# Kernel optimization log

Hardware: AMD Instinct MI355X
Metric: run time of the kernel (lower is better)

The kernel has to match this reference:

```python
"""One inference step of a chunk-causal hybrid streaming encoder (1 layer).

Each layer is a single post-norm (DeepNorm) mixer sub-layer with parallel head
groups. One combined input projection produces, for every branch, its input and
a SiLU gate path:
  pooling branch (Mamba-style widened PoolFormer multi-scale pooling, 4 channel
  groups, trailing windows 2/4/8/16) and differential-attention branch (6 heads,
  two softmax maps per head, chunk-causal block mask, NoPE). Gated branch outputs
  are concatenated and mapped by one output projection:
  x <- LayerNorm(alpha * x + W_out [silu(g_pool) * pool(u), silu(g_attn) * diffattn(q,k,v)]).

Inputs:
  x_prompt   (BATCH, SEQ, D_MODEL)        first chunks of BATCH new streams, positions 0..SEQ-1
  x_sample   (DEC_BATCH, DEC_SEQ, D_MODEL) next frames of DEC_BATCH running streams,
                                            positions PAST_LEN..PAST_LEN+DEC_SEQ-1
  cache_k    (DEPTH, DEC_BATCH, PAST_LEN, N_HEADS, 2*HEAD_DIM)  cached [k1|k2] rows
  cache_v    (DEPTH, DEC_BATCH, PAST_LEN, N_HEADS, V_DIM)       cached value rows
  state_pool (DEPTH, DEC_BATCH, POOL_HIST, POOL_WIDTH)          last 15 pooling-branch input rows
  weights (leading DEPTH axis): w_in, pool_w, pool_b, pool_scale, lambda_q1, lambda_k1,
  lambda_q2, lambda_k2, subln_g, w_out, ln_g, ln_b

Output tuple:
  y_prompt        (BATCH, SEQ, D_MODEL)
  y_sample        (DEC_BATCH, DEC_SEQ, D_MODEL)
  k_prompt        (DEPTH, BATCH, SEQ, N_HEADS, 2*HEAD_DIM)
  v_prompt        (DEPTH, BATCH, SEQ, N_HEADS, V_DIM)
  pool_prompt     (DEPTH, BATCH, POOL_HIST, POOL_WIDTH)
  k_sample        (DEPTH, DEC_BATCH, DEC_SEQ, N_HEADS, 2*HEAD_DIM)
  v_sample        (DEPTH, DEC_BATCH, DEC_SEQ, N_HEADS, V_DIM)
  pool_sample     (DEPTH, DEC_BATCH, POOL_HIST, POOL_WIDTH)
"""
import math
import jax, jax.numpy as jnp
from jax import lax

D_MODEL = 1024
BATCH = 2
SEQ = 16384
DEPTH = 1
DEC_BATCH = 8
DEC_SEQ = 32
PAST_LEN = 1024

CHUNK = 64
Q_BLOCK = 128
POOL_WINDOWS = (2, 4, 8, 16)
POOL_GROUPS = len(POOL_WINDOWS)
POOL_WIDTH = D_MODEL // 4
POOL_GROUP_DIM = POOL_WIDTH // POOL_GROUPS
POOL_HIST = max(POOL_WINDOWS) - 1
ATTN_WIDTH = D_MODEL - POOL_WIDTH
HEAD_DIM = 64
V_DIM = 2 * HEAD_DIM
N_HEADS = ATTN_WIDTH // V_DIM
MIX_WIDTH = POOL_WIDTH + ATTN_WIDTH
IN_WIDTH = 2 * POOL_WIDTH + 4 * ATTN_WIDTH
IN_SPLITS = (POOL_WIDTH, 2 * POOL_WIDTH, 2 * POOL_WIDTH + ATTN_WIDTH,
             2 * POOL_WIDTH + 2 * ATTN_WIDTH, 2 * POOL_WIDTH + 3 * ATTN_WIDTH)
ATTN_SCALE = HEAD_DIM ** -0.5
DEEPNORM_ALPHA = (2.0 * DEPTH) ** 0.25
DEEPNORM_BETA = (8.0 * DEPTH) ** -0.25
LN_EPS = 1e-5
SUBLN_EPS = 1e-5


def _lambda_init(layer_idx):
    return 0.8 - 0.6 * math.exp(-0.3 * layer_idx)


def _pool_mixer(u, hist, n_valid_hist, pool_w, pool_b, pool_scale):
    """Multi-scale trailing mean pooling minus identity, per-group linear, per-channel scale.
    u: (B, T, POOL_WIDTH); hist: (B, POOL_HIST, POOL_WIDTH) preceding rows (zeros if none)."""
    f32 = jnp.float32
    B, T, P = u.shape
    ext = jnp.concatenate([hist.astype(f32), u.astype(f32)], axis=1)
    cs = jnp.concatenate([jnp.zeros((B, 1, P), f32), jnp.cumsum(ext, axis=1)], axis=1)
    end = cs[:, POOL_HIST + 1:POOL_HIST + 1 + T]
    t = jnp.arange(T)
    outs = []
    for g, w in enumerate(POOL_WINDOWS):
        lo, hi = g * POOL_GROUP_DIM, (g + 1) * POOL_GROUP_DIM
        start = cs[:, POOL_HIST + 1 - w:POOL_HIST + 1 - w + T, lo:hi]
        cnt = jnp.minimum(w, n_valid_hist + t + 1).astype(f32)
        outs.append((end[..., lo:hi] - start) / cnt[None, :, None])
    pooled = jnp.concatenate(outs, axis=-1) - u.astype(f32)
    pg = pooled.reshape(B, T, POOL_GROUPS, POOL_GROUP_DIM)
    mixed = jnp.einsum("btgc,gcd->btgd", pg, pool_w.astype(f32)) + pool_b.astype(f32)
    return mixed.reshape(B, T, P) * pool_scale.astype(f32)


def _diff_attend(q, k, v, q_pos, k_pos, lam, lam_init, subln_g):
    """Differential attention with block-causal chunk mask.
    q: (B,Tq,H,2,Dh), k: (B,Tk,H,2,Dh), v: (B,Tk,H,V) -> (B,Tq,H,V) float32."""
    f32 = jnp.float32
    s = jnp.einsum("bqhcd,bkhcd->bhcqk", q.astype(f32), k.astype(f32)) * ATTN_SCALE
    visible = (k_pos[None, :] // CHUNK) <= (q_pos[:, None] // CHUNK)
    s = jnp.where(visible[None, None, None], s, -jnp.inf)
    p = jax.nn.softmax(s, axis=-1)
    a = p[:, :, 0] - lam * p[:, :, 1]
    o = jnp.einsum("bhqk,bkhv->bqhv", a, v.astype(f32))
    o = o * lax.rsqrt(jnp.mean(o * o, axis=-1, keepdims=True) + SUBLN_EPS)
    return o * subln_g.astype(f32) * (1.0 - lam_init)


def _prompt_attention(q, k, v, lam, lam_init, subln_g):
    """Sweep 128-query blocks over all SEQ keys (chunk mask applied per block)."""
    B, S = q.shape[:2]
    nblk = S // Q_BLOCK
    qb = q.reshape(B, nblk, Q_BLOCK, N_HEADS, 2, HEAD_DIM).transpose(1, 0, 2, 3, 4, 5)
    k_pos = jnp.arange(S)

    def one_block(args):
        q_blk, i = args
        q_pos = i * Q_BLOCK + jnp.arange(Q_BLOCK)
        return _diff_attend(q_blk, k, v, q_pos, k_pos, lam, lam_init, subln_g)

    o = lax.map(one_block, (qb, jnp.arange(nblk)))
    return o.transpose(1, 0, 2, 3, 4).reshape(B, S, N_HEADS, V_DIM)


def _layer(x, pool_hist, n_valid_hist, k_past, v_past, blocked, lam_init,
           w_in, pool_w, pool_b, pool_scale, lq1, lk1, lq2, lk2, subln_g, w_out, ln_g, ln_b):
    f32 = jnp.float32
    B, T, _ = x.shape
    proj = jnp.einsum("btd,de->bte", x, w_in)
    u, g_pool, q, k, v, g_attn = jnp.split(proj, IN_SPLITS, axis=-1)

    pool_out = _pool_mixer(u, pool_hist, n_valid_hist, pool_w, pool_b, pool_scale)

    q = q.reshape(B, T, N_HEADS, 2, HEAD_DIM)
    k_rows = k.reshape(B, T, N_HEADS, 2 * HEAD_DIM)
    v_rows = v.reshape(B, T, N_HEADS, V_DIM)
    lam = (jnp.exp(jnp.sum(lq1.astype(f32) * lk1.astype(f32)))
           - jnp.exp(jnp.sum(lq2.astype(f32) * lk2.astype(f32))) + lam_init)
    if blocked:
        attn = _prompt_attention(q, k_rows.reshape(B, T, N_HEADS, 2, HEAD_DIM), v_rows,
                                 lam, lam_init, subln_g)
    else:
        pos0 = k_past.shape[1]
        k_all = jnp.concatenate([k_past.astype(k_rows.dtype), k_rows], axis=1)
        v_all = jnp.concatenate([v_past.astype(v_rows.dtype), v_rows], axis=1)
        attn = _diff_attend(q, k_all.reshape(B, pos0 + T, N_HEADS, 2, HEAD_DIM), v_all,
                            pos0 + jnp.arange(T), jnp.arange(pos0 + T), lam, lam_init, subln_g)

    mixed = jnp.concatenate([jax.nn.silu(g_pool.astype(f32)) * pool_out,
                             jax.nn.silu(g_attn.astype(f32)) * attn.reshape(B, T, ATTN_WIDTH)],
                            axis=-1)
    out = jnp.einsum("bte,ed->btd", mixed, w_out.astype(f32))

    z = DEEPNORM_ALPHA * x.astype(f32) + out
    mu = jnp.mean(z, axis=-1, keepdims=True)
    var = jnp.mean(jnp.square(z - mu), axis=-1, keepdims=True)
    y = (z - mu) * lax.rsqrt(var + LN_EPS) * ln_g.astype(f32) + ln_b.astype(f32)

    new_pool = jnp.concatenate([pool_hist.astype(u.dtype), u], axis=1)[:, -POOL_HIST:]
    return y.astype(x.dtype), k_rows, v_rows, new_pool


def setup_inputs(seed: int = 0) -> dict:
    key = jax.random.key(seed)
    ks = jax.random.split(key, 20)
    f32 = jnp.float32
    nrm = lambda k, s: jax.random.normal(k, s, f32)
    return {
        "x_prompt": nrm(ks[0], (BATCH, SEQ, D_MODEL)),
        "x_sample": nrm(ks[1], (DEC_BATCH, DEC_SEQ, D_MODEL)),
        "cache_k": nrm(ks[2], (DEPTH, DEC_BATCH, PAST_LEN, N_HEADS, 2 * HEAD_DIM)),
        "cache_v": nrm(ks[3], (DEPTH, DEC_BATCH, PAST_LEN, N_HEADS, V_DIM)),
        "state_pool": nrm(ks[4], (DEPTH, DEC_BATCH, POOL_HIST, POOL_WIDTH)),
        "w_in": nrm(ks[5], (DEPTH, D_MODEL, IN_WIDTH)) * D_MODEL ** -0.5,
        "pool_w": nrm(ks[6], (DEPTH, POOL_GROUPS, POOL_GROUP_DIM, POOL_GROUP_DIM)) * POOL_GROUP_DIM ** -0.5,
        "pool_b": 0.01 * nrm(ks[7], (DEPTH, POOL_GROUPS, POOL_GROUP_DIM)),
        "pool_scale": 1.0 + 0.1 * nrm(ks[8], (DEPTH, POOL_WIDTH)),
        "lambda_q1": 0.1 * nrm(ks[9], (DEPTH, HEAD_DIM)),
        "lambda_k1": 0.1 * nrm(ks[10], (DEPTH, HEAD_DIM)),
        "lambda_q2": 0.1 * nrm(ks[11], (DEPTH, HEAD_DIM)),
        "lambda_k2": 0.1 * nrm(ks[12], (DEPTH, HEAD_DIM)),
        "subln_g": 1.0 + 0.01 * nrm(ks[13], (DEPTH, V_DIM)),
        "w_out": nrm(ks[14], (DEPTH, MIX_WIDTH, D_MODEL)) * (MIX_WIDTH ** -0.5) * DEEPNORM_BETA,
        "ln_g": 1.0 + 0.01 * nrm(ks[15], (DEPTH, D_MODEL)),
        "ln_b": 0.01 * nrm(ks[16], (DEPTH, D_MODEL)),
    }


def reference(x_prompt, x_sample, cache_k, cache_v, state_pool,
              w_in, pool_w, pool_b, pool_scale, lambda_q1, lambda_k1, lambda_q2, lambda_k2,
              subln_g, w_out, ln_g, ln_b):
    yp, ys = x_prompt, x_sample
    kp_l, vp_l, pp_l, ks_l, vs_l, ps_l = [], [], [], [], [], []
    n_valid_sample = min(PAST_LEN, POOL_HIST)
    for l in range(DEPTH):
        lam_init = _lambda_init(l)
        params = (w_in[l], pool_w[l], pool_b[l], pool_scale[l], lambda_q1[l], lambda_k1[l],
                  lambda_q2[l], lambda_k2[l], subln_g[l], w_out[l], ln_g[l], ln_b[l])
        zero_hist = jnp.zeros((yp.shape[0], POOL_HIST, POOL_WIDTH), yp.dtype)
        yp, kp, vp, pp = _layer(yp, zero_hist, 0, None, None, True, lam_init, *params)
        ys, kn, vn, pn = _layer(ys, state_pool[l], n_valid_sample, cache_k[l], cache_v[l],
                                False, lam_init, *params)
        kp_l.append(kp); vp_l.append(vp); pp_l.append(pp)
        ks_l.append(kn); vs_l.append(vn); ps_l.append(pn)
    k_prompt = jnp.stack(kp_l)
    v_prompt = jnp.stack(vp_l)
    pool_prompt = jnp.stack(pp_l)
    k_sample = jnp.stack(ks_l)
    v_sample = jnp.stack(vs_l)
    pool_sample = jnp.stack(ps_l)
    return (yp, ys, k_prompt, v_prompt, pool_prompt, k_sample, v_sample, pool_sample)
```

## Files before the change

kernel.hip:

```cpp
#include <hip/hip_runtime.h>
#include <hip/hip_cooperative_groups.h>
#include <cstdio>
#include <cstdint>
namespace cg = cooperative_groups;

typedef short bf16x8 __attribute__((ext_vector_type(8)));
typedef float f32x16 __attribute__((ext_vector_type(16)));
typedef float f32x4 __attribute__((ext_vector_type(4)));
typedef float f32x2 __attribute__((ext_vector_type(2)));
typedef __bf16 bf16x2_t __attribute__((ext_vector_type(2)));
typedef unsigned u32x4 __attribute__((ext_vector_type(4)));
typedef unsigned u32x2 __attribute__((ext_vector_type(2)));
typedef unsigned short u16;

#define MFMA32(a, b, c) __builtin_amdgcn_mfma_f32_32x32x16_bf16((a), (b), (c), 0, 0, 0)
#define DI __device__ __forceinline__

constexpr int NP = 32768, NS = 256, NT = NP + NS;
constexpr int INW = 3584, SEQ = 16384, SKV = 1088;
constexpr int LDS_BYTES = 147456;
constexpr int LDS_SLOT = 147440;
constexpr int XOFF = 73728;

constexpr size_t WS_CTRL = 0;
constexpr size_t WS_XB = 4096;
constexpr size_t WS_WTIN = WS_XB + (size_t)NT * 1024 * 2;
constexpr size_t WS_WTOUT = WS_WTIN + (size_t)INW * 1024 * 2;
constexpr size_t WS_PWT = WS_WTOUT + (size_t)1024 * 1024 * 2;
constexpr size_t WS_U = WS_PWT + 32768;
constexpr size_t WS_GP = WS_U + (size_t)NT * 256 * 4;
constexpr size_t WS_QB = WS_GP + (size_t)NT * 256 * 4;
constexpr size_t WS_KB = WS_QB + (size_t)NT * 768 * 2;
constexpr size_t WS_KBS = WS_KB + (size_t)NP * 768 * 2;
constexpr size_t WS_VT = WS_KBS + (size_t)8 * SKV * 768 * 2;
constexpr size_t WS_VTS = WS_VT + (size_t)12 * 128 * SEQ * 2;
constexpr size_t WS_GA = WS_VTS + (size_t)48 * 128 * SKV * 2;
constexpr size_t WS_MIX = WS_GA + (size_t)NT * 768 * 2;
constexpr size_t WS_END = WS_MIX + (size_t)NT * 1024 * 2;

constexpr size_t O_YP = 0, O_KP = 33816576, O_VP = 58982400, O_PP = 84148224, O_KS = 84155904, O_VS = 84352512, O_PS = 84549120;

constexpr float QSCALE = 0.125f * 1.4426950408889634f;
constexpr float DN_ALPHA = 1.189207115002721f;

struct Params {
    const float* x_prompt; const float* x_sample; const float* cache_k; const float* cache_v; const float* state_pool;
    const float* w_in; const float* pool_w; const float* pool_b; const float* pool_scale;
    const float* lq1; const float* lk1; const float* lq2; const float* lk2; const float* subln_g;
    const float* w_out; const float* ln_g; const float* ln_b;
    float* out; unsigned char* ws;
};

extern __shared__ __attribute__((aligned(16))) unsigned char smem[];

DI unsigned pk(float lo, float hi) { f32x2 v = {lo, hi}; bf16x2_t b = __builtin_convertvector(v, bf16x2_t); return __builtin_bit_cast(unsigned, b); }
DI u16 bf1(float x) { __bf16 b = (__bf16)x; return __builtin_bit_cast(u16, b); }
DI float bf_lo(unsigned w) { return __uint_as_float(w << 16); }
DI float bf_hi(unsigned w) { return __uint_as_float(w & 0xffff0000u); }
DI float silu(float v) { return v / (1.0f + __expf(-v)); }
DI float wave_sum(float v) {
#pragma unroll
    for (int o = 32; o > 0; o >>= 1) v += __shfl_xor(v, o);
    return v;
}
typedef __amdgpu_buffer_rsrc_t rsrc_t;
DI rsrc_t mkrsrc(const void* p) { return __builtin_amdgcn_make_buffer_rsrc((void*)p, 0, 0x7fffffff, 0x00020000); }
DI u32x4 bload(rsrc_t rs, unsigned voff, unsigned soff) { return __builtin_amdgcn_raw_buffer_load_b128(rs, voff, soff, 0); }
#define LAUNDER(x) asm volatile("" : "+v"(x))
DI int perm16(int s) { return (s & ~12) | ((s & 4) << 1) | ((s & 8) >> 1); }

DI void phase0(const Params& p, int tid) {
    const size_t g0 = (size_t)blockIdx.x * 512 + tid, gs = (size_t)gridDim.x * 512;
    unsigned char* ws = p.ws;
    if (g0 == 0) { unsigned* c = (unsigned*)(ws + WS_CTRL); c[0] = 0u; c[1] = 0u; }
    {
        u16* xb = (u16*)(ws + WS_XB);
        for (size_t i = g0; i < (size_t)NT * 128; i += gs) {
            const size_t e = i * 8;
            const float* s = e < (size_t)NP * 1024 ? p.x_prompt + e : p.x_sample + (e - (size_t)NP * 1024);
            const f32x4 a = *(const f32x4*)s, b = *(const f32x4*)(s + 4);
            u32x4 w; w.x = pk(a.x, a.y); w.y = pk(a.z, a.w); w.z = pk(b.x, b.y); w.w = pk(b.z, b.w);
            *(u32x4*)(xb + e) = w;
        }
    }
    {
        u16* wt = (u16*)(ws + WS_WTIN);
        for (size_t i = g0; i < (size_t)INW * 128; i += gs) {
            const int n = (int)(i % INW), k8 = (int)(i / INW);
            const float* s = p.w_in + (size_t)k8 * 8 * INW + n;
            float v[8];
#pragma unroll
            for (int j = 0; j < 8; ++j) v[j] = s[(size_t)j * INW];
            u32x4 w; w.x = pk(v[0], v[1]); w.y = pk(v[2], v[3]); w.z = pk(v[4], v[5]); w.w = pk(v[6], v[7]);
            *(u32x4*)(wt + (size_t)n * 1024 + k8 * 8) = w;
        }
    }
    {
        u16* wt = (u16*)(ws + WS_WTOUT);
        for (size_t i = g0; i < (size_t)1024 * 128; i += gs) {
            const int n = (int)(i & 1023), k8 = (int)(i >> 10);
            const float* s = p.w_out + (size_t)k8 * 8 * 1024 + n;
            float v[8];
#pragma unroll
            for (int j = 0; j < 8; ++j) v[j] = s[(size_t)j * 1024];
            u32x4 w; w.x = pk(v[0], v[1]); w.y = pk(v[2], v[3]); w.z = pk(v[4], v[5]); w.w = pk(v[6], v[7]);
            *(u32x4*)(wt + (size_t)n * 1024 + k8 * 8) = w;
        }
    }
    {
        u16* pw = (u16*)(ws + WS_PWT);
        for (size_t i = g0; i < 16384; i += gs) {
            const int g = (int)(i >> 12), d = (int)((i >> 6) & 63), c = (int)(i & 63);
            pw[i] = bf1(p.pool_w[g * 4096 + c * 64 + d]);
        }
    }
    {
        u16* kb = (u16*)(ws + WS_KBS);
        for (size_t i = g0; i < (size_t)8 * 1024 * 96; i += gs) {
            const size_t e = i * 8; const int b = (int)(e / (1024 * 768)); const int rem = (int)(e % (1024 * 768));
            const float* s = p.cache_k + e;
            const f32x4 a = *(const f32x4*)s, c = *(const f32x4*)(s + 4);
            u32x4 w; w.x = pk(a.x, a.y); w.y = pk(a.z, a.w); w.z = pk(c.x, c.y); w.w = pk(c.z, c.w);
            *(u32x4*)(kb + (size_t)b * SKV * 768 + rem) = w;
        }
        for (size_t i = g0; i < (size_t)8 * 32 * 96; i += gs) {
            const int e = (int)i * 8; const int b = e / (32 * 768), rem = e % (32 * 768);
            u32x4 z = {0u, 0u, 0u, 0u};
            *(u32x4*)(kb + ((size_t)b * SKV + 1056) * 768 + rem) = z;
        }
    }
    {
        u16* vt = (u16*)(ws + WS_VTS);
        for (size_t i = g0; i < (size_t)48 * 64 * 128; i += gs) {
            const int d = (int)(i & 127), s16 = (int)((i >> 7) & 63), bh = (int)(i >> 13), b = bh / 6, h = bh % 6;
            const float* s = p.cache_v + ((size_t)(b * 1024 + s16 * 16) * 6 + h) * 128 + d;
            float v[16];
#pragma unroll
            for (int j = 0; j < 16; ++j) v[j] = s[(size_t)j * 768];
            u32x4 w0, w1;
            w0.x = pk(v[0], v[1]); w0.y = pk(v[2], v[3]); w0.z = pk(v[8], v[9]); w0.w = pk(v[10], v[11]);
            w1.x = pk(v[4], v[5]); w1.y = pk(v[6], v[7]); w1.z = pk(v[12], v[13]); w1.w = pk(v[14], v[15]);
            u16* dst = vt + ((size_t)bh * 128 + d) * SKV + s16 * 16;
            *(u32x4*)dst = w0; *(u32x4*)(dst + 8) = w1;
        }
        for (size_t i = g0; i < (size_t)48 * 128 * 4; i += gs) {
            u32x4 z = {0u, 0u, 0u, 0u};
            *(u32x4*)(vt + (i >> 2) * SKV + 1056 + (i & 3) * 8) = z;
        }
    }
}

template <int MB, int NB>
DI void mma_ktile(int aoff, int boff, int r, int hh, f32x16 (&acc)[MB][NB]) {
    const int sw = (r >> 1) & 7;
#pragma unroll
    for (int ks = 0; ks < 4; ++ks) {
        const int co = ((2 * ks + hh) ^ sw) << 4;
        bf16x8 a[MB], b[NB];
#pragma unroll
        for (int mb = 0; mb < MB; ++mb) a[mb] = *(const bf16x8*)(smem + aoff + (mb * 32 + r) * 128 + co);
#pragma unroll
        for (int nb = 0; nb < NB; ++nb) b[nb] = *(const bf16x8*)(smem + boff + (nb * 32 + r) * 128 + co);
#pragma unroll
        for (int mb = 0; mb < MB; ++mb)
#pragma unroll
            for (int nb = 0; nb < NB; ++nb) acc[mb][nb] = MFMA32(a[mb], b[nb], acc[mb][nb]);
    }
}

DI void phase1(const Params& p, int tid) {
    const int lane = tid & 63, w = tid >> 6, r = lane & 31, hh = lane >> 5, wm = w >> 2, wn = w & 3;
    unsigned char* ws = p.ws;
    const u16* xb = (const u16*)(ws + WS_XB); const u16* wt = (const u16*)(ws + WS_WTIN);
    const int lrow = tid >> 3, lch = tid & 7;
    const int ldst = lrow * 128 + ((lch ^ ((lrow >> 1) & 7)) << 4);
    const unsigned voff = (unsigned)(lrow * 2048 + lch * 16);
    for (int u = blockIdx.x; u < 129 * 14; u += gridDim.x) {
        const int pm = u / 14, pn = u % 14;
        const rsrc_t ag = mkrsrc((const unsigned char*)xb + (size_t)pm * 256 * 2048);
        const rsrc_t bg = mkrsrc((const unsigned char*)wt + (size_t)pn * 256 * 2048);
        f32x16 acc[4][2];
#pragma unroll
        for (int a = 0; a < 4; ++a)
#pragma unroll
            for (int b = 0; b < 2; ++b)
#pragma unroll
                for (int i = 0; i < 16; ++i) acc[a][b][i] = 0.f;
        u32x4 ra[4], rb[4];
#pragma unroll
        for (int i = 0; i < 4; ++i) { ra[i] = bload(ag, voff, i * 131072); rb[i] = bload(bg, voff, i * 131072); }
#pragma unroll
        for (int i = 0; i < 4; ++i) { *(u32x4*)(smem + ldst + i * 8192) = ra[i]; *(u32x4*)(smem + 32768 + ldst + i * 8192) = rb[i]; }
        __syncthreads();
        for (int kt = 0; kt < 16; ++kt) {
            const int cur = (kt & 1) * 65536, nxt = 65536 - cur;
            if (kt < 15) {
#pragma unroll
                for (int i = 0; i < 4; ++i) { ra[i] = bload(ag, voff, (kt + 1) * 128 + i * 131072); rb[i] = bload(bg, voff, (kt + 1) * 128 + i * 131072); }
            }
            mma_ktile<4, 2>(cur + wm * 16384, cur + 32768 + wn * 8192, r, hh, acc);
            if (kt < 15) {
#pragma unroll
                for (int i = 0; i < 4; ++i) { *(u32x4*)(smem + nxt + ldst + i * 8192) = ra[i]; *(u32x4*)(smem + nxt + 32768 + ldst + i * 8192) = rb[i]; }
            }
            __syncthreads();
        }
        int rbase = pm * 256 + wm * 128 + 4 * hh, ct0 = wn * 64 + r;
        LAUNDER(rbase); LAUNDER(ct0);
        const bool smp = (pm == 128);
        float* out = p.out;
        if (pn == 0) {
            float* U = (float*)(ws + WS_U);
#pragma unroll
            for (int mb = 0; mb < 4; ++mb)
#pragma unroll
                for (int i = 0; i < 16; ++i) {
                    const int R = rbase + mb * 32 + (i & 3) + 8 * (i >> 2);
#pragma unroll
                    for (int nb = 0; nb < 2; ++nb) {
                        const int col = ct0 + nb * 32; const float v = acc[mb][nb][i];
                        U[(size_t)R * 256 + col] = v;
                        if (!smp) { const int t = R & 16383; if (t >= 16369) out[O_PP + (size_t)((R >> 14) * 15 + (t - 16369)) * 256 + col] = v; }
                        else { const int rs = R - NP, t = rs & 31; if (t >= 17) out[O_PS + (size_t)((rs >> 5) * 15 + (t - 17)) * 256 + col] = v; }
                    }
                }
        } else if (pn == 1) {
            float* G = (float*)(ws + WS_GP);
#pragma unroll
            for (int mb = 0; mb < 4; ++mb)
#pragma unroll
                for (int i = 0; i < 16; ++i) {
                    const int R = rbase + mb * 32 + (i & 3) + 8 * (i >> 2);
#pragma unroll
                    for (int nb = 0; nb < 2; ++nb) G[(size_t)R * 256 + ct0 + nb * 32] = silu(acc[mb][nb][i]);
                }
        } else if (pn < 5) {
            u16* Q = (u16*)(ws + WS_QB) + (pn - 2) * 256 + ct0;
#pragma unroll
            for (int mb = 0; mb < 4; ++mb)
#pragma unroll
                for (int i = 0; i < 16; ++i) {
                    const int R = rbase + mb * 32 + (i & 3) + 8 * (i >> 2);
#pragma unroll
                    for (int nb = 0; nb < 2; ++nb) Q[(size_t)R * 768 + nb * 32] = bf1(acc[mb][nb][i] * QSCALE);
                }
        } else if (pn < 8) {
            const int cc0 = (pn - 5) * 256 + ct0;
            u16* KB = (u16*)(ws + WS_KB); u16* KS = (u16*)(ws + WS_KBS);
#pragma unroll
            for (int mb = 0; mb < 4; ++mb)
#pragma unroll
                for (int i = 0; i < 16; ++i) {
                    const int R = rbase + mb * 32 + (i & 3) + 8 * (i >> 2);
#pragma unroll
                    for (int nb = 0; nb < 2; ++nb) {
                        const int cc = cc0 + nb * 32; const float v = acc[mb][nb][i];
                        if (!smp) { out[O_KP + (size_t)R * 768 + cc] = v; KB[(size_t)R * 768 + cc] = bf1(v); }
                        else { const int rs = R - NP; out[O_KS + (size_t)rs * 768 + cc] = v; KS[((size_t)(rs >> 5) * SKV + 1024 + (rs & 31)) * 768 + cc] = bf1(v); }
                    }
                }
        } else if (pn < 11) {
            const int cc0 = (pn - 8) * 256 + ct0;
            u16* VT = (u16*)(ws + WS_VT); u16* VS = (u16*)(ws + WS_VTS);
#pragma unroll
            for (int mb = 0; mb < 4; ++mb)
#pragma unroll
                for (int nb = 0; nb < 2; ++nb) {
                    const int cc = cc0 + nb * 32, h = cc >> 7, d = cc & 127;
#pragma unroll
                    for (int j4 = 0; j4 < 4; ++j4) {
                        const int R0 = rbase + mb * 32 + 8 * j4;
                        const float v0 = acc[mb][nb][4 * j4], v1 = acc[mb][nb][4 * j4 + 1], v2 = acc[mb][nb][4 * j4 + 2], v3 = acc[mb][nb][4 * j4 + 3];
                        u32x2 pkd; pkd.x = pk(v0, v1); pkd.y = pk(v2, v3);
                        if (!smp) {
                            float* o = out + O_VP + (size_t)R0 * 768 + cc; o[0] = v0; o[768] = v1; o[1536] = v2; o[2304] = v3;
                            const int b = R0 >> 14, s = R0 & 16383;
                            *(u32x2*)(VT + ((size_t)(b * 6 + h) * 128 + d) * SEQ + perm16(s)) = pkd;
                        } else {
                            const int rs = R0 - NP;
                            float* o = out + O_VS + (size_t)rs * 768 + cc; o[0] = v0; o[768] = v1; o[1536] = v2; o[2304] = v3;
                            *(u32x2*)(VS + ((size_t)((rs >> 5) * 6 + h) * 128 + d) * SKV + 1024 + perm16(rs & 31)) = pkd;
                        }
                    }
                }
        } else {
            u16* G = (u16*)(ws + WS_GA) + (pn - 11) * 256 + ct0;
#pragma unroll
            for (int mb = 0; mb < 4; ++mb)
#pragma unroll
                for (int i = 0; i < 16; ++i) {
                    const int R = rbase + mb * 32 + (i & 3) + 8 * (i >> 2);
#pragma unroll
                    for (int nb = 0; nb < 2; ++nb) G[(size_t)R * 768 + nb * 32] = bf1(silu(acc[mb][nb][i]));
                }
        }
    }
}

DI void attn_unit(const Params& p, int tid, int qtok0, int h, const u16* kbase, const u16* vbase, int vstride, int ntiles, bool sample, float lam) {
    const int lane = tid & 63, w = tid >> 6, r = lane & 31, hh = lane >> 5, pair = w >> 1, cm = w & 1;
    unsigned char* ws = p.ws;
    int ntw = sample ? (pair == 0 ? ntiles : 0) : (ntiles - 1 + (pair >> 1));
    ntw = __builtin_amdgcn_readfirstlane(ntw);
    bf16x8 Qf[4];
    {
        const u16* qrow = (const u16*)(ws + WS_QB) + (size_t)(qtok0 + pair * 32 + r) * 768 + h * 128 + cm * 64 + hh * 8;
#pragma unroll
        for (int ks = 0; ks < 4; ++ks) {
            if (ntw > 0) Qf[ks] = *(const bf16x8*)(qrow + ks * 16);
            else Qf[ks] = (bf16x8){0, 0, 0, 0, 0, 0, 0, 0};
        }
    }
    f32x16 O[4];
#pragma unroll
    for (int d = 0; d < 4; ++d)
#pragma unroll
        for (int i = 0; i < 16; ++i) O[d][i] = 0.f;
    float m = -1e30f, l = 0.f;

    const int krow = tid >> 4, kch = tid & 15;
    const int kdst = krow * 256 + ((kch ^ (krow & 15)) << 4);
    const rsrc_t kg = mkrsrc(kbase);
    const unsigned kvo = (unsigned)(krow * 1536 + kch * 16);
    const int vrow = tid >> 3, vch = tid & 7;
    const int vdst = 16384 + vrow * 128 + ((vch ^ ((vrow >> 1) & 7)) << 4);
    const rsrc_t vg = mkrsrc(vbase);
    const unsigned vvo = (unsigned)(vrow * vstride * 2 + vch * 16);
    const unsigned vstep = 128u * (unsigned)vstride;
    u32x4 rk[2], rv[2];
#pragma unroll
    for (int i = 0; i < 2; ++i) { rk[i] = bload(kg, kvo, i * 49152); rv[i] = bload(vg, vvo, i * vstep); }
#pragma unroll
    for (int i = 0; i < 2; ++i) { *(u32x4*)(smem + kdst + i * 8192) = rk[i]; *(u32x4*)(smem + vdst + i * 8192) = rv[i]; }
    __syncthreads();
    const int ksw = r & 15, vsw = (r >> 1) & 7;
    for (int t = 0; t < ntiles; ++t) {
        const int cur = (t & 1) * 32768, nxt = 32768 - cur;
        if (t + 1 < ntiles) {
#pragma unroll
            for (int i = 0; i < 2; ++i) { rk[i] = bload(kg, kvo, ((t + 1) * 64 + i * 32) * 1536); rv[i] = bload(vg, vvo, (t + 1) * 128 + i * vstep); }
        }
        if (t < ntw) {
            f32x16 S0, S1;
#pragma unroll
            for (int i = 0; i < 16; ++i) { S0[i] = 0.f; S1[i] = 0.f; }
            const int kro = cur + r * 256;
#pragma unroll
            for (int ks = 0; ks < 4; ++ks) {
                const int co = ((cm * 8 + ks * 2 + hh) ^ ksw) << 4;
                const bf16x8 a0 = *(const bf16x8*)(smem + kro + co);
                const bf16x8 a1 = *(const bf16x8*)(smem + kro + 8192 + co);
                S0 = MFMA32(a0, Qf[ks], S0); S1 = MFMA32(a1, Qf[ks], S1);
            }
            if (sample && t == ntiles - 1) {
#pragma unroll
                for (int i = 0; i < 16; ++i) S1[i] = -INFINITY;
            }
            float mx = S0[0];
#pragma unroll
            for (int i = 1; i < 16; ++i) mx = fmaxf(mx, S0[i]);
#pragma unroll
            for (int i = 0; i < 16; ++i) mx = fmaxf(mx, S1[i]);
            mx = fmaxf(mx, __shfl_xor(mx, 32));
            if (__any(mx > m + 8.0f)) {
                const float mn = fmaxf(m, mx);
                const float alpha = __builtin_amdgcn_exp2f(m - mn);
#pragma unroll
                for (int d = 0; d < 4; ++d) O[d] *= alpha;
                l *= alpha; m = mn;
            }
            float ls = 0.f;
#pragma unroll
            for (int i = 0; i < 16; ++i) { S0[i] = __builtin_amdgcn_exp2f(S0[i] - m); S1[i] = __builtin_amdgcn_exp2f(S1[i] - m); ls += S0[i] + S1[i]; }
            l += ls;
            bf16x8 Pf[4];
            {
                u32x4 q;
                q.x = pk(S0[0], S0[1]); q.y = pk(S0[2], S0[3]); q.z = pk(S0[4], S0[5]); q.w = pk(S0[6], S0[7]); Pf[0] = __builtin_bit_cast(bf16x8, q);
                q.x = pk(S0[8], S0[9]); q.y = pk(S0[10], S0[11]); q.z = pk(S0[12], S0[13]); q.w = pk(S0[14], S0[15]); Pf[1] = __builtin_bit_cast(bf16x8, q);
                q.x = pk(S1[0], S1[1]); q.y = pk(S1[2], S1[3]); q.z = pk(S1[4], S1[5]); q.w = pk(S1[6], S1[7]); Pf[2] = __builtin_bit_cast(bf16x8, q);
                q.x = pk(S1[8], S1[9]); q.y = pk(S1[10], S1[11]); q.z = pk(S1[12], S1[13]); q.w = pk(S1[14], S1[15]); Pf[3] = __builtin_bit_cast(bf16x8, q);
            }
            const int vro = cur + 16384 + r * 128;
#pragma unroll
            for (int kk = 0; kk < 4; ++kk) {
                const int co = ((2 * kk + hh) ^ vsw) << 4;
#pragma unroll
                for (int d = 0; d < 4; ++d) {
                    const bf16x8 v = *(const bf16x8*)(smem + vro + d * 4096 + co);
                    O[d] = MFMA32(v, Pf[kk], O[d]);
                }
            }
        }
        if (t + 1 < ntiles) {
#pragma unroll
            for (int i = 0; i < 2; ++i) { *(u32x4*)(smem + nxt + kdst + i * 8192) = rk[i]; *(u32x4*)(smem + nxt + vdst + i * 8192) = rv[i]; }
        }
        __syncthreads();
    }
    const float lt = l + __shfl_xor(l, 32);
    const float inv = 1.0f / lt;
    int xo = XOFF + pair * 16384 + lane * 4;
    LAUNDER(xo);
    if (cm == 1 && ntw > 0) {
        const float sc = lam * inv;
#pragma unroll
        for (int d = 0; d < 4; ++d)
#pragma unroll
            for (int i = 0; i < 16; ++i) *(float*)(smem + xo + (d * 16 + i) * 256) = O[d][i] * sc;
    }
    __syncthreads();
    if (cm == 0 && ntw > 0) {
        float ss = 0.f;
#pragma unroll
        for (int d = 0; d < 4; ++d)
#pragma unroll
            for (int i = 0; i < 16; ++i) { const float v = O[d][i] * inv - *(const float*)(smem + xo + (d * 16 + i) * 256); O[d][i] = v; ss += v * v; }
        asm volatile("" ::: "memory");
        ss += __shfl_xor(ss, 32);
        const float rstd = rsqrtf(ss * (1.0f / 128.0f) + 1e-5f) * 0.8f;
        int tok = qtok0 + pair * 32 + r, hh4 = 4 * hh;
        LAUNDER(tok); LAUNDER(hh4);
        const u16* ga = (const u16*)(ws + WS_GA) + (size_t)tok * 768 + h * 128;
        u16* mo = (u16*)(ws + WS_MIX) + (size_t)tok * 1024 + 256 + h * 128;
#pragma unroll
        for (int d = 0; d < 4; ++d)
#pragma unroll
            for (int j4 = 0; j4 < 4; ++j4) {
                const int d0 = d * 32 + 8 * j4 + hh4;
                const u32x2 g = *(const u32x2*)(ga + d0);
                const f32x4 sg = *(const f32x4*)(p.subln_g + d0);
                const float v0 = O[d][4 * j4] * rstd * sg.x * bf_lo(g.x), v1 = O[d][4 * j4 + 1] * rstd * sg.y * bf_hi(g.x);
                const float v2 = O[d][4 * j4 + 2] * rstd * sg.z * bf_lo(g.y), v3 = O[d][4 * j4 + 3] * rstd * sg.w * bf_hi(g.y);
                u32x2 o; o.x = pk(v0, v1); o.y = pk(v2, v3);
                *(u32x2*)(mo + d0) = o;
                if (j4 & 1) asm volatile("" ::: "memory");
            }
    }
}

DI void pool_unit(const Params& p, int tid, int pu) {
    const int lane = tid & 63, w = tid >> 6, r = lane & 31, hh = lane >> 5;
    unsigned char* ws = p.ws;
    const float* U = (const float*)(ws + WS_U);
    const int tok0 = pu * 32; const bool smp = tok0 >= NP;
    float* E = (float*)smem;
    u16* PA = (u16*)(smem + 49152);
#pragma unroll 1
    for (int i = tid; i < 47 * 64; i += 512) {
        const int row = i >> 6, c4 = (i & 63) * 4; f32x4 v;
        if (row < 15) {
            if (smp) v = *(const f32x4*)(p.state_pool + ((size_t)((tok0 - NP) >> 5) * 15 + row) * 256 + c4);
            else if ((tok0 & 16383) == 0) v = (f32x4){0.f, 0.f, 0.f, 0.f};
            else v = *(const f32x4*)(U + (size_t)(tok0 - 15 + row) * 256 + c4);
        } else v = *(const f32x4*)(U + (size_t)(tok0 + row - 15) * 256 + c4);
        *(f32x4*)(E + row * 256 + c4) = v;
    }
    __syncthreads();
    {
        const int c = tid & 255, th = tid >> 8, g = c >> 6, wdw = 2 << g, tin0 = tok0 & 16383;
#pragma unroll 1
        for (int tt = 0; tt < 16; ++tt) {
            const int t = th * 16 + tt; float s = 0.f;
#pragma unroll 2
            for (int i = 0; i < wdw; ++i) s += E[(15 + t - i) * 256 + c];
            const int cnt = smp ? wdw : min(wdw, tin0 + t + 1);
            const float pooled = s / (float)cnt - E[(15 + t) * 256 + c];
            PA[t * 264 + c] = bf1(pooled);
        }
    }
    __syncthreads();
    {
        const int g = w >> 1, nb = w & 1;
        const u16* pw = (const u16*)(ws + WS_PWT) + (size_t)(g * 64 + nb * 32 + r) * 64 + hh * 8;
        f32x16 acc;
#pragma unroll
        for (int i = 0; i < 16; ++i) acc[i] = 0.f;
#pragma unroll
        for (int ks = 0; ks < 4; ++ks) {
            const bf16x8 a = *(const bf16x8*)(PA + r * 264 + g * 64 + ks * 16 + hh * 8);
            const bf16x8 b = *(const bf16x8*)(pw + ks * 16);
            acc = MFMA32(a, b, acc);
        }
        const int col = g * 64 + nb * 32 + r; const float pb = p.pool_b[col], ps = p.pool_scale[col];
        const float* G = (const float*)(ws + WS_GP); u16* mo = (u16*)(ws + WS_MIX);
#pragma unroll
        for (int i = 0; i < 16; ++i) {
            const int tok = tok0 + (i & 3) + 8 * (i >> 2) + 4 * hh;
            mo[(size_t)tok * 1024 + col] = bf1((acc[i] + pb) * ps * G[(size_t)tok * 256 + col]);
        }
    }
    __syncthreads();
}

DI void phase2(const Params& p, int tid) {
    unsigned char* ws = p.ws;
    const int lane = tid & 63;
    const float sa = wave_sum(p.lq1[lane] * p.lk1[lane]), sb = wave_sum(p.lq2[lane] * p.lk2[lane]);
    const float lam = __expf(sa) - __expf(sb) + 0.2f;
    const u16* KB = (const u16*)(ws + WS_KB); const u16* VT = (const u16*)(ws + WS_VT);
    for (int pi = blockIdx.x; pi < 768; pi += gridDim.x) {
        int bh, j;
        if (gridDim.x == 256) { const int xcd = blockIdx.x & 7, slot = blockIdx.x >> 3, rnd = pi >> 8; bh = rnd * 4 + (xcd & 3); j = slot + 32 * (xcd >> 2); }
        else { bh = pi >> 6; j = pi & 63; }
        const int b = bh / 6, h = bh % 6;
        for (int half = 0; half < 2; ++half) {
            const int qb = half == 0 ? 127 - j : j;
            attn_unit(p, tid, b * SEQ + qb * 128, h, KB + (size_t)b * SEQ * 768 + h * 128, VT + (size_t)bh * 128 * SEQ, SEQ, 2 * qb + 2, false, lam);
        }
    }
    unsigned* ctrl = (unsigned*)(ws + WS_CTRL);
    const u16* KS = (const u16*)(ws + WS_KBS); const u16* VS = (const u16*)(ws + WS_VTS);
    for (;;) {
        if (tid == 0) *(volatile int*)(smem + LDS_SLOT) = (int)atomicAdd(ctrl, 1u);
        __syncthreads();
        const int u = *(volatile int*)(smem + LDS_SLOT);
        __syncthreads();
        if (u >= 48 + 1032) break;
        if (u < 48) {
            const int b = u / 6, h = u % 6;
            attn_unit(p, tid, NP + b * 32, h, KS + (size_t)b * SKV * 768 + h * 128, VS + (size_t)u * 128 * SKV, SKV, 17, true, lam);
        } else pool_unit(p, tid, u - 48);
    }
}

constexpr int STG3 = 73728;
template <int HF>
DI void p3_half(f32x16 (&acc)[2][2], u32x4& ra, u32x4 (&rb)[8], rsrc_t ag, rsrc_t bg, unsigned voff, int ldst, int w, int r, int hh) {
#pragma unroll 2
    for (int kt = 0; kt < 16; ++kt) {
        const int cur = (kt & 1) * STG3, nxt = STG3 - cur;
        const bool more = (HF == 0) || (kt < 15);
        if (more) {
            const int n = HF * 16 + kt + 1, nkt = n & 15, nhf = n >> 4;
            ra = bload(ag, voff, nkt * 128);
#pragma unroll
            for (int i = 0; i < 8; ++i) rb[i] = bload(bg, voff, (nhf * 512 + i * 64) * 2048 + nkt * 128);
        }
        mma_ktile<2, 2>(cur, cur + 8192 + w * 8192, r, hh, acc);
        if (more) {
            *(u32x4*)(smem + nxt + ldst) = ra;
#pragma unroll
            for (int i = 0; i < 8; ++i) *(u32x4*)(smem + nxt + 8192 + ldst + i * 8192) = rb[i];
        }
        __syncthreads();
    }
}

DI void phase3(const Params& p, int tid) {
    const int lane = tid & 63, w = tid >> 6, r = lane & 31, hh = lane >> 5;
    unsigned char* ws = p.ws;
    const u16* mix = (const u16*)(ws + WS_MIX); const u16* wt = (const u16*)(ws + WS_WTOUT);
    const int lrow = tid >> 3, lch = tid & 7;
    const int ldst = lrow * 128 + ((lch ^ ((lrow >> 1) & 7)) << 4);
    const unsigned voff = (unsigned)(lrow * 2048 + lch * 16);
    for (int um = blockIdx.x; um < NT / 64; um += gridDim.x) {
        const int row0 = um * 64;
        const rsrc_t ag = mkrsrc((const unsigned char*)mix + (size_t)row0 * 2048);
        const rsrc_t bg = mkrsrc(wt);
        f32x16 acc0[2][2], acc1[2][2];
#pragma unroll
        for (int a = 0; a < 2; ++a)
#pragma unroll
            for (int b = 0; b < 2; ++b)
#pragma unroll
                for (int i = 0; i < 16; ++i) { acc0[a][b][i] = 0.f; acc1[a][b][i] = 0.f; }
        u32x4 ra, rb[8];
        ra = bload(ag, voff, 0);
#pragma unroll
        for (int i = 0; i < 8; ++i) rb[i] = bload(bg, voff, i * 131072);
        *(u32x4*)(smem + ldst) = ra;
#pragma unroll
        for (int i = 0; i < 8; ++i) *(u32x4*)(smem + 8192 + ldst + i * 8192) = rb[i];
        __syncthreads();
        p3_half<0>(acc0, ra, rb, ag, bg, voff, ldst, w, r, hh);
        p3_half<1>(acc1, ra, rb, ag, bg, voff, ldst, w, r, hh);
        float* T = (float*)smem;
#pragma unroll
        for (int mbs = 0; mbs < 2; ++mbs) {
            int tb = (4 * hh * 1024 + w * 64 + r) * 4;
            LAUNDER(tb);
#pragma unroll
            for (int nb = 0; nb < 2; ++nb)
#pragma unroll
                for (int i = 0; i < 16; ++i) {
                    const int o = ((i & 3) + 8 * (i >> 2)) * 4096 + nb * 128;
                    *(float*)(smem + tb + o) = acc0[mbs][nb][i]; *(float*)(smem + tb + o + 2048) = acc1[mbs][nb][i];
                }
            __syncthreads();
#pragma unroll 1
            for (int rr = 0; rr < 4; ++rr) {
                int rl = w * 4 + rr; LAUNDER(rl);
                const int R = row0 + mbs * 32 + rl;
                const float* xr = R < NP ? p.x_prompt + (size_t)R * 1024 : p.x_sample + (size_t)(R - NP) * 1024;
                f32x4 z[4]; float s = 0.f;
#pragma unroll
                for (int j = 0; j < 4; ++j) {
                    const int col = j * 256 + lane * 4;
                    const f32x4 o = *(const f32x4*)(T + rl * 1024 + col), xv = *(const f32x4*)(xr + col);
                    z[j] = xv * DN_ALPHA + o; s += (z[j].x + z[j].y) + (z[j].z + z[j].w);
                }
                const float mu = wave_sum(s) * (1.0f / 1024.0f);
                float q = 0.f;
#pragma unroll
                for (int j = 0; j < 4; ++j) { const f32x4 d = z[j] - mu; q += (d.x * d.x + d.y * d.y) + (d.z * d.z + d.w * d.w); }
                const float rstd = rsqrtf(wave_sum(q) * (1.0f / 1024.0f) + 1e-5f);
                float* yo = p.out + O_YP + (size_t)R * 1024;
#pragma unroll
                for (int j = 0; j < 4; ++j) {
                    const int col = j * 256 + lane * 4;
                    const f32x4 g = *(const f32x4*)(p.ln_g + col), bb = *(const f32x4*)(p.ln_b + col);
                    *(f32x4*)(yo + col) = (z[j] - mu) * rstd * g + bb;
                }
            }
            __syncthreads();
        }
    }
}

__global__ void __launch_bounds__(512) fwd_kernel(Params p) {
    cg::grid_group grid = cg::this_grid();
    const int tid = threadIdx.x;
    phase0(p, tid);
    grid.sync();
    phase1(p, tid);
    grid.sync();
    phase2(p, tid);
    grid.sync();
    phase3(p, tid);
}

extern "C" void kernel_launch(void* const* d_in, const int* in_sizes, int n_in, void* d_out, int out_size, void* d_ws, size_t ws_size, hipStream_t stream) {
    static int grid = 0;
    if (grid == 0) {
        if (n_in != 17 || ws_size < WS_END) { fprintf(stderr, "kernel_launch: unexpected n_in %d / ws_size %zu (need %zu)\n", n_in, ws_size, (size_t)WS_END); grid = -1; return; }
        int dev = 0, cus = 0, per_cu = 0;
        hipGetDevice(&dev);
        hipDeviceGetAttribute(&cus, hipDeviceAttributeMultiprocessorCount, dev);
        if (hipFuncSetAttribute((const void*)fwd_kernel, hipFuncAttributeMaxDynamicSharedMemorySize, LDS_BYTES) != hipSuccess) { fprintf(stderr, "kernel_launch: hipFuncSetAttribute failed\n"); grid = -1; return; }
        if (hipOccupancyMaxActiveBlocksPerMultiprocessor(&per_cu, (const void*)fwd_kernel, 512, LDS_BYTES) != hipSuccess || per_cu < 1) { fprintf(stderr, "kernel_launch: occupancy query gave %d\n", per_cu); per_cu = 1; }
        (void)hipGetLastError();
        grid = cus * per_cu;
        fprintf(stderr, "kernel_launch: grid %d (cus %d x %d)\n", grid, cus, per_cu);
    }
    if (grid < 0) return;
    Params p{};
    p.x_prompt = (const float*)d_in[0]; p.x_sample = (const float*)d_in[1]; p.cache_k = (const float*)d_in[2]; p.cache_v = (const float*)d_in[3]; p.state_pool = (const float*)d_in[4];
    p.w_in = (const float*)d_in[5]; p.pool_w = (const float*)d_in[6]; p.pool_b = (const float*)d_in[7]; p.pool_scale = (const float*)d_in[8];
    p.lq1 = (const float*)d_in[9]; p.lk1 = (const float*)d_in[10]; p.lq2 = (const float*)d_in[11]; p.lk2 = (const float*)d_in[12]; p.subln_g = (const float*)d_in[13];
    p.w_out = (const float*)d_in[14]; p.ln_g = (const float*)d_in[15]; p.ln_b = (const float*)d_in[16];
    p.out = (float*)d_out; p.ws = (unsigned char*)d_ws;
    void* args[] = {&p};
    hipError_t e = hipLaunchCooperativeKernel((const void*)fwd_kernel, dim3(grid), dim3(512), args, LDS_BYTES, stream);
    if (e != hipSuccess) fprintf(stderr, "kernel_launch: cooperative launch failed: %s (grid %d)\n", hipGetErrorString(e), grid);
}
```

Before: 2.335 ms.

## Replace GEMM phases with pipelined 256x256 MFMA engine and split LayerNorm epilogue

Replaces the phase1 input-projection and phase3 output-projection GEMMs with a new 256x256-tile GEMM engine. The engine uses direct global-to-LDS loads, 16x16x32 MFMAs, XCD-aware tile ordering and a hand-scheduled double-buffered pipeline. The output projection now writes the residual sum plus per-row partial sums, and a separate pass after a new barrier finishes the LayerNorm. The one-pass variance it uses can lose precision. The cooperative grid.sync calls are replaced by custom atomic counter barriers, zeroed by a host memset each launch, and the fp32-to-bf16 conversion loops in phase0 are unrolled four-wide for more loads in flight.

```diff
diff --git a/kernel.hip b/kernel.hip
--- a/kernel.hip
+++ b/kernel.hip
@@ -36,7 +36,8 @@
 constexpr size_t WS_VTS = WS_VT + (size_t)12 * 128 * SEQ * 2;
 constexpr size_t WS_GA = WS_VTS + (size_t)48 * 128 * SKV * 2;
 constexpr size_t WS_MIX = WS_GA + (size_t)NT * 768 * 2;
-constexpr size_t WS_END = WS_MIX + (size_t)NT * 1024 * 2;
+constexpr size_t WS_ST = WS_MIX + (size_t)NT * 1024 * 2;
+constexpr size_t WS_END = WS_ST + (size_t)NT * 16 * 8;
 
 constexpr size_t O_YP = 0, O_KP = 33816576, O_VP = 58982400, O_PP = 84148224, O_KS = 84155904, O_VS = 84352512, O_PS = 84549120;
 
@@ -69,18 +70,42 @@
 #define LAUNDER(x) asm volatile("" : "+v"(x))
 DI int perm16(int s) { return (s & ~12) | ((s & 4) << 1) | ((s & 8) >> 1); }
 
+DI void grid_barrier(unsigned* cnt) {
+    __syncthreads();
+    if (threadIdx.x == 0) {
+        __builtin_amdgcn_fence(__ATOMIC_RELEASE, "agent");
+        __hip_atomic_fetch_add(cnt, 1u, __ATOMIC_RELAXED, __HIP_MEMORY_SCOPE_AGENT);
+        const unsigned want = gridDim.x;
+        while (__hip_atomic_load(cnt, __ATOMIC_RELAXED, __HIP_MEMORY_SCOPE_AGENT) < want) __builtin_amdgcn_s_sleep(2);
+        __builtin_amdgcn_fence(__ATOMIC_ACQUIRE, "agent");
+    }
+    __syncthreads();
+}
 DI void phase0(const Params& p, int tid) {
     const size_t g0 = (size_t)blockIdx.x * 512 + tid, gs = (size_t)gridDim.x * 512;
     unsigned char* ws = p.ws;
-    if (g0 == 0) { unsigned* c = (unsigned*)(ws + WS_CTRL); c[0] = 0u; c[1] = 0u; }
     {
         u16* xb = (u16*)(ws + WS_XB);
-        for (size_t i = g0; i < (size_t)NT * 128; i += gs) {
-            const size_t e = i * 8;
-            const float* s = e < (size_t)NP * 1024 ? p.x_prompt + e : p.x_sample + (e - (size_t)NP * 1024);
-            const f32x4 a = *(const f32x4*)s, b = *(const f32x4*)(s + 4);
-            u32x4 w; w.x = pk(a.x, a.y); w.y = pk(a.z, a.w); w.z = pk(b.x, b.y); w.w = pk(b.z, b.w);
-            *(u32x4*)(xb + e) = w;
+        const size_t N = (size_t)NT * 128;
+        for (size_t i0 = g0; i0 < N; i0 += 4 * gs) {
+            f32x4 a[4], b[4];
+#pragma unroll
+            for (int u = 0; u < 4; ++u) {
+                const size_t i = i0 + u * gs;
+                if (i < N) {
+                    const size_t e = i * 8;
+                    const float* s = e < (size_t)NP * 1024 ? p.x_prompt + e : p.x_sample + (e - (size_t)NP * 1024);
+                    a[u] = *(const f32x4*)s; b[u] = *(const f32x4*)(s + 4);
+                }
+            }
+#pragma unroll
+            for (int u = 0; u < 4; ++u) {
+                const size_t i = i0 + u * gs;
+                if (i < N) {
+                    u32x4 w; w.x = pk(a[u].x, a[u].y); w.y = pk(a[u].z, a[u].w); w.z = pk(b[u].x, b[u].y); w.w = pk(b[u].z, b[u].w);
+                    *(u32x4*)(xb + i * 8) = w;
+                }
+            }
         }
     }
     {
@@ -116,12 +141,20 @@
     }
     {
         u16* kb = (u16*)(ws + WS_KBS);
-        for (size_t i = g0; i < (size_t)8 * 1024 * 96; i += gs) {
-            const size_t e = i * 8; const int b = (int)(e / (1024 * 768)); const int rem = (int)(e % (1024 * 768));
-            const float* s = p.cache_k + e;
-            const f32x4 a = *(const f32x4*)s, c = *(const f32x4*)(s + 4);
-            u32x4 w; w.x = pk(a.x, a.y); w.y = pk(a.z, a.w); w.z = pk(c.x, c.y); w.w = pk(c.z, c.w);
-            *(u32x4*)(kb + (size_t)b * SKV * 768 + rem) = w;
+        const size_t NK = (size_t)8 * 1024 * 96;
+        for (size_t i0 = g0; i0 < NK; i0 += 4 * gs) {
+            f32x4 a[4], c[4];
+#pragma unroll
+            for (int u = 0; u < 4; ++u) { const size_t i = i0 + u * gs; if (i < NK) { const float* s = p.cache_k + i * 8; a[u] = *(const f32x4*)s; c[u] = *(const f32x4*)(s + 4); } }
+#pragma unroll
+            for (int u = 0; u < 4; ++u) {
+                const size_t i = i0 + u * gs;
+                if (i < NK) {
+                    const size_t e = i * 8; const int b = (int)(e / (1024 * 768)); const int rem = (int)(e % (1024 * 768));
+                    u32x4 w; w.x = pk(a[u].x, a[u].y); w.y = pk(a[u].z, a[u].w); w.z = pk(c[u].x, c[u].y); w.w = pk(c[u].z, c[u].w);
+                    *(u32x4*)(kb + (size_t)b * SKV * 768 + rem) = w;
+                }
+            }
         }
         for (size_t i = g0; i < (size_t)8 * 32 * 96; i += gs) {
             const int e = (int)i * 8; const int b = e / (32 * 768), rem = e % (32 * 768);
@@ -150,11 +183,12 @@
     }
 }
 
-template <int MB, int NB>
+template <int MB, int NB, bool FENCE = false>
 DI void mma_ktile(int aoff, int boff, int r, int hh, f32x16 (&acc)[MB][NB]) {
     const int sw = (r >> 1) & 7;
 #pragma unroll
     for (int ks = 0; ks < 4; ++ks) {
+        if (FENCE && (ks > 0)) __builtin_amdgcn_sched_barrier(0);
         const int co = ((2 * ks + hh) ^ sw) << 4;
         bf16x8 a[MB], b[NB];
 #pragma unroll
@@ -168,133 +202,217 @@
     }
 }
 
-DI void phase1(const Params& p, int tid) {
-    const int lane = tid & 63, w = tid >> 6, r = lane & 31, hh = lane >> 5, wm = w >> 2, wn = w & 3;
-    unsigned char* ws = p.ws;
-    const u16* xb = (const u16*)(ws + WS_XB); const u16* wt = (const u16*)(ws + WS_WTIN);
-    const int lrow = tid >> 3, lch = tid & 7;
-    const int ldst = lrow * 128 + ((lch ^ ((lrow >> 1) & 7)) << 4);
-    const unsigned voff = (unsigned)(lrow * 2048 + lch * 16);
-    for (int u = blockIdx.x; u < 129 * 14; u += gridDim.x) {
-        const int pm = u / 14, pn = u % 14;
-        const rsrc_t ag = mkrsrc((const unsigned char*)xb + (size_t)pm * 256 * 2048);
-        const rsrc_t bg = mkrsrc((const unsigned char*)wt + (size_t)pn * 256 * 2048);
-        f32x16 acc[4][2];
-#pragma unroll
-        for (int a = 0; a < 4; ++a)
+namespace pg8 {
+#define PG8_LAS __attribute__((address_space(3)))
+typedef unsigned short bf16_t;
+typedef short bf16x8 __attribute__((ext_vector_type(8)));
+typedef float f32x4 __attribute__((ext_vector_type(4)));
+typedef unsigned u32x4 __attribute__((ext_vector_type(4)));
+constexpr int BM = 256, BK = 64, HALF = 128, HTB = HALF * BK * 2  , STAGE_BYTES = 8 * HTB, NXCD = 8, WGM = 8;
+
+__host__ __device__ __forceinline__ int lds_byte(int r, int c) { const int st = (r >> 4) * 2 + (c >> 5), rr = r & 15, cc = c & 31, ob = rr * 64 + cc * 2; return st * 1024 + (ob ^ (((ob >> 9) & 1) << 5)); }
+__host__ __device__ __forceinline__ void stage_rc(int b, int& R, int& C) { const int st = b / 1024, sb = b % 1024, swz = sb ^ (((sb >> 9) & 1) << 5); R = (st >> 1) * 16 + swz / 64; C = (st & 1) * 32 + (swz % 64) / 2; }
+__host__ __device__ __forceinline__ int perm32(int rho) { const int n = rho >> 4, i = rho & 15; return 8 * (i >> 2) + 4 * n + (i & 3); }
+
+struct Unit { int pm, pn; };
+struct Gemm { const bf16_t* A; const bf16_t* Bt; int M, N, K; };
+
+struct StaticOrder {
+    int nM, nN, nwg, G, c;
+    __host__ __device__ void init(int M, int N, int G_, int c_) { nM = M / BM; nN = N / BM; nwg = nM * nN; G = G_; c = c_; }
+    __host__ __device__ bool next(int i, Unit& u) const {
+        const long L = (long)i * G + c; if (L >= nwg) return false;
+        int wgid = (int)L; { const int q = nwg / NXCD, r = nwg % NXCD, xcd = wgid % NXCD, off = wgid / NXCD; wgid = (xcd < r ? xcd * (q + 1) : r * (q + 1) + (xcd - r) * q) + off; }
+        const int nig = WGM * nN, gid = wgid / nig, fm = gid * WGM, gsz = (nM - fm) < WGM ? (nM - fm) : WGM;
+        u.pm = fm + ((wgid % nig) % gsz); u.pn = (wgid % nig) / gsz; return true;
+    }
+    __device__ __forceinline__ void a_ready(const Unit&) const {}
+    __device__ __forceinline__ void done(const Unit&) const {}
+};
+
+typedef float f32x2 __attribute__((ext_vector_type(2)));
+template <class Epi, class Sched, bool ALIGN_EPI = false, bool SP2 = false>
+__device__ __forceinline__ void gemm_phase(PG8_LAS unsigned char* lds, const Gemm g, const Sched& S, const Epi& E) {
+    const int tid = threadIdx.x, wid = __builtin_amdgcn_readfirstlane(tid >> 6), lane = tid & 63, wr = wid >> 2, wc = wid & 3, fr = lane & 15, fq = lane >> 4;
+    const int K = g.K, nt = K / BK;
+    unsigned voffA[2], voffB[2];
+#pragma unroll
+    for (int i = 0; i < 2; ++i) { int R, C; stage_rc(tid * 16 + i * 8192, R, C); const int Rb = Epi::PERM ? ((R & ~31) + perm32(R & 31)) : R;
+        voffA[i] = (unsigned)(R * K + C) * 2u; voffB[i] = (unsigned)(Rb * K + C) * 2u; }
+    const size_t kstep = (size_t)(BK * 2);
+    const size_t hstep = (size_t)HALF * K * 2;
+    const size_t tstep = 2 * hstep;
+    const unsigned ldsw = (unsigned)wid * 1024u;
+    const int aoff = lds_byte(wr * 64 + fr, fq * 8), boff = lds_byte(wc * 32 + fr, fq * 8);
+#define PG8_SA(b, h) (((b) * 2 + (h)) * HTB)
+#define PG8_SB(b, h) ((4 + (b) * 2 + (h)) * HTB)
+#define PG8_STAGE(bufoff, gbase, voff) do { _Pragma("unroll") for (int _i = 0; _i < 2; ++_i) \
+        __builtin_amdgcn_global_load_lds((const unsigned*)((const char*)(gbase) + (voff)[_i]), (PG8_LAS unsigned*)(lds + (bufoff) + ldsw + _i * 8192), 16, 0, 0); } while (0)
+#define PG8_LDA(dst, b, h) do { _Pragma("unroll") for (int m = 0; m < 4; ++m) _Pragma("unroll") for (int k = 0; k < 2; ++k) dst[m][k] = *(const PG8_LAS bf16x8*)(lds + PG8_SA(b, h) + aoff + m * 2048 + k * 1024); } while (0)
+#define PG8_LDB(dst, b, h) do { _Pragma("unroll") for (int n = 0; n < 2; ++n) _Pragma("unroll") for (int k = 0; k < 2; ++k) dst[n][k] = *(const PG8_LAS bf16x8*)(lds + PG8_SB(b, h) + boff + n * 2048 + k * 1024); } while (0)
+#define PG8_MMA(ai, bj, At, Bt) do { __builtin_amdgcn_s_setprio(1); _Pragma("unroll") for (int m = 0; m < 4; ++m) _Pragma("unroll") for (int n = 0; n < 2; ++n) _Pragma("unroll") for (int k = 0; k < 2; ++k) \
+        acc[ai][bj][m][n] = __builtin_amdgcn_mfma_f32_16x16x32_bf16(Bt[n][k], At[m][k], acc[ai][bj][m][n], 0, 0, 0); __builtin_amdgcn_s_setprio(0); } while (0)
+#define PG8_WAIT_V(n) asm volatile("s_waitcnt vmcnt(" #n ")" ::: "memory")
+#define PG8_WAIT_L(n) asm volatile("s_waitcnt lgkmcnt(" #n ")" ::: "memory")
+#define PG8_BAR __builtin_amdgcn_s_barrier()
+#define PG8_SCHED __builtin_amdgcn_sched_barrier(0)
+    Unit cur, nxt; int ui = 0;
+    if (!S.next(0, cur)) return;
+    f32x4 acc[2][2][4][2];
+#pragma unroll
+    for (int a = 0; a < 2; ++a)
+#pragma unroll
+        for (int b = 0; b < 2; ++b)
+#pragma unroll
+            for (int m = 0; m < 4; ++m)
+#pragma unroll
+                for (int n = 0; n < 2; ++n) acc[a][b][m][n] = (f32x4){0.f, 0.f, 0.f, 0.f};
+    bf16x8 At[4][2], B0[2][2], B1[2][2];
+    const char* cA = (const char*)g.A + (size_t)cur.pm * tstep; const char* cB = (const char*)g.Bt + (size_t)cur.pn * tstep;
+    S.a_ready(cur);
+    if constexpr (SP2) {
+        PG8_STAGE(PG8_SB(0, 0), cB, voffB); PG8_STAGE(PG8_SB(0, 1), cB + hstep, voffB); PG8_STAGE(PG8_SA(0, 0), cA, voffA); PG8_STAGE(PG8_SA(0, 1), cA + hstep, voffA);
+        if (wr == 1) PG8_BAR;
+        PG8_WAIT_V(2); PG8_BAR;
+        PG8_STAGE(PG8_SB(1, 0), cB + kstep, voffB); PG8_STAGE(PG8_SA(1, 0), cA + kstep, voffA); PG8_STAGE(PG8_SB(1, 1), cB + hstep + kstep, voffB);
+        PG8_WAIT_V(6); PG8_BAR;
+    } else {
+        PG8_STAGE(PG8_SB(0, 0), cB, voffB); PG8_STAGE(PG8_SA(0, 0), cA, voffA); PG8_STAGE(PG8_SB(0, 1), cB + hstep, voffB); PG8_STAGE(PG8_SA(0, 1), cA + hstep, voffA);
+        if (wr == 1) PG8_BAR;
+        PG8_WAIT_V(4); PG8_BAR;
+        PG8_STAGE(PG8_SB(1, 0), cB + kstep, voffB); PG8_STAGE(PG8_SA(1, 0), cA + kstep, voffA); PG8_STAGE(PG8_SB(1, 1), cB + hstep + kstep, voffB);
+        PG8_WAIT_V(6); PG8_BAR;
+    }
+    for (;;) {
+        const bool has_next = S.next(ui + 1, nxt);
+        const char* nA = has_next ? (const char*)g.A + (size_t)nxt.pm * tstep : cA; const char* nB = has_next ? (const char*)g.Bt + (size_t)nxt.pn * tstep : cB;
+        for (int t = 0; t < nt; t += 2) {
+            const bool last = (t == nt - 2);
+            const char* a1 = cA + (size_t)(t + 1) * kstep;
+            const char* a2 = last ? nA : cA + (size_t)(t + 2) * kstep; const char* b2 = last ? nB : cB + (size_t)(t + 2) * kstep;
+            const char* a3 = a2 + kstep; const char* b3 = b2 + kstep;
+            if (last && has_next) S.a_ready(nxt);
+            if constexpr (SP2) {
+            PG8_LDB(B0, 0, 0); PG8_LDB(B1, 0, 1); PG8_SCHED; PG8_LDA(At, 0, 0); PG8_STAGE(PG8_SA(1, 1), a1 + hstep, voffA);
+            PG8_WAIT_V(8); PG8_WAIT_L(0); PG8_BAR; PG8_MMA(0, 0, At, B0); PG8_MMA(0, 1, At, B1); PG8_BAR; PG8_SCHED;
+            PG8_LDA(At, 0, 1); PG8_STAGE(PG8_SB(0, 0), b2, voffB); PG8_STAGE(PG8_SB(0, 1), b2 + hstep, voffB); PG8_STAGE(PG8_SA(0, 0), a2, voffA);
+            PG8_WAIT_V(8); PG8_WAIT_L(0); PG8_BAR; PG8_MMA(1, 0, At, B0); PG8_MMA(1, 1, At, B1); PG8_BAR; PG8_SCHED;
+            PG8_LDB(B0, 1, 0); PG8_LDB(B1, 1, 1); PG8_SCHED; PG8_LDA(At, 1, 0); PG8_STAGE(PG8_SA(0, 1), a2 + hstep, voffA);
+            PG8_WAIT_V(8); PG8_WAIT_L(0); PG8_BAR; PG8_MMA(0, 0, At, B0); PG8_MMA(0, 1, At, B1); PG8_BAR; PG8_SCHED;
+            PG8_LDA(At, 1, 1); PG8_STAGE(PG8_SB(1, 0), b3, voffB); PG8_STAGE(PG8_SB(1, 1), b3 + hstep, voffB); PG8_STAGE(PG8_SA(1, 0), a3, voffA);
+            PG8_WAIT_V(8); PG8_WAIT_L(0); PG8_BAR; PG8_MMA(1, 0, At, B0); PG8_MMA(1, 1, At, B1); PG8_BAR; PG8_SCHED;
+            } else {
+            PG8_LDB(B0, 0, 0); PG8_SCHED; PG8_LDA(At, 0, 0); PG8_STAGE(PG8_SA(1, 1), a1 + hstep, voffA);
+            PG8_WAIT_L(8); PG8_BAR; PG8_WAIT_L(0); PG8_MMA(0, 0, At, B0); PG8_BAR; PG8_SCHED;
+            PG8_LDB(B1, 0, 1); PG8_STAGE(PG8_SB(0, 0), b2, voffB);
+            PG8_BAR; PG8_WAIT_L(0); PG8_MMA(0, 1, At, B1); PG8_BAR;
+            PG8_LDA(At, 0, 1); PG8_STAGE(PG8_SA(0, 0), a2, voffA);
+            PG8_BAR; PG8_WAIT_L(0); PG8_MMA(1, 0, At, B0); PG8_BAR; PG8_SCHED;
+            PG8_STAGE(PG8_SB(0, 1), b2 + hstep, voffB);
+            PG8_WAIT_V(6); PG8_BAR; PG8_MMA(1, 1, At, B1); PG8_BAR;
+            PG8_LDB(B0, 1, 0); PG8_SCHED; PG8_LDA(At, 1, 0); PG8_STAGE(PG8_SA(0, 1), a2 + hstep, voffA);
+            PG8_WAIT_L(8); PG8_BAR; PG8_WAIT_L(0); PG8_MMA(0, 0, At, B0); PG8_BAR; PG8_SCHED;
+            PG8_LDB(B1, 1, 1); PG8_STAGE(PG8_SB(1, 0), b3, voffB);
+            PG8_BAR; PG8_WAIT_L(0); PG8_MMA(0, 1, At, B1); PG8_BAR;
+            PG8_LDA(At, 1, 1); PG8_STAGE(PG8_SA(1, 0), a3, voffA);
+            PG8_BAR; PG8_WAIT_L(0); PG8_MMA(1, 0, At, B0); PG8_BAR; PG8_SCHED;
+            PG8_STAGE(PG8_SB(1, 1), b3 + hstep, voffB);
+            PG8_WAIT_V(6); PG8_BAR; PG8_MMA(1, 1, At, B1); PG8_BAR;
+            }
+        }
+        if constexpr (ALIGN_EPI) { if (wr == 0) PG8_BAR; }
+        if constexpr (!Epi::AFTER_DRAIN) { E(acc, cur, wr, wc, fr, fq); S.done(cur); }
+        if (!has_next) break;
+#pragma unroll
+        for (int a = 0; a < 2; ++a)
 #pragma unroll
             for (int b = 0; b < 2; ++b)
 #pragma unroll
-                for (int i = 0; i < 16; ++i) acc[a][b][i] = 0.f;
-        u32x4 ra[4], rb[4];
-#pragma unroll
-        for (int i = 0; i < 4; ++i) { ra[i] = bload(ag, voff, i * 131072); rb[i] = bload(bg, voff, i * 131072); }
-#pragma unroll
-        for (int i = 0; i < 4; ++i) { *(u32x4*)(smem + ldst + i * 8192) = ra[i]; *(u32x4*)(smem + 32768 + ldst + i * 8192) = rb[i]; }
-        __syncthreads();
-        for (int kt = 0; kt < 16; ++kt) {
-            const int cur = (kt & 1) * 65536, nxt = 65536 - cur;
-            if (kt < 15) {
-#pragma unroll
-                for (int i = 0; i < 4; ++i) { ra[i] = bload(ag, voff, (kt + 1) * 128 + i * 131072); rb[i] = bload(bg, voff, (kt + 1) * 128 + i * 131072); }
-            }
-            mma_ktile<4, 2>(cur + wm * 16384, cur + 32768 + wn * 8192, r, hh, acc);
-            if (kt < 15) {
-#pragma unroll
-                for (int i = 0; i < 4; ++i) { *(u32x4*)(smem + nxt + ldst + i * 8192) = ra[i]; *(u32x4*)(smem + nxt + 32768 + ldst + i * 8192) = rb[i]; }
-            }
-            __syncthreads();
-        }
-        int rbase = pm * 256 + wm * 128 + 4 * hh, ct0 = wn * 64 + r;
-        LAUNDER(rbase); LAUNDER(ct0);
-        const bool smp = (pm == 128);
-        float* out = p.out;
-        if (pn == 0) {
-            float* U = (float*)(ws + WS_U);
-#pragma unroll
-            for (int mb = 0; mb < 4; ++mb)
-#pragma unroll
-                for (int i = 0; i < 16; ++i) {
-                    const int R = rbase + mb * 32 + (i & 3) + 8 * (i >> 2);
-#pragma unroll
-                    for (int nb = 0; nb < 2; ++nb) {
-                        const int col = ct0 + nb * 32; const float v = acc[mb][nb][i];
-                        U[(size_t)R * 256 + col] = v;
-                        if (!smp) { const int t = R & 16383; if (t >= 16369) out[O_PP + (size_t)((R >> 14) * 15 + (t - 16369)) * 256 + col] = v; }
-                        else { const int rs = R - NP, t = rs & 31; if (t >= 17) out[O_PS + (size_t)((rs >> 5) * 15 + (t - 17)) * 256 + col] = v; }
-                    }
-                }
-        } else if (pn == 1) {
-            float* G = (float*)(ws + WS_GP);
-#pragma unroll
-            for (int mb = 0; mb < 4; ++mb)
-#pragma unroll
-                for (int i = 0; i < 16; ++i) {
-                    const int R = rbase + mb * 32 + (i & 3) + 8 * (i >> 2);
-#pragma unroll
-                    for (int nb = 0; nb < 2; ++nb) G[(size_t)R * 256 + ct0 + nb * 32] = silu(acc[mb][nb][i]);
-                }
-        } else if (pn < 5) {
-            u16* Q = (u16*)(ws + WS_QB) + (pn - 2) * 256 + ct0;
-#pragma unroll
-            for (int mb = 0; mb < 4; ++mb)
-#pragma unroll
-                for (int i = 0; i < 16; ++i) {
-                    const int R = rbase + mb * 32 + (i & 3) + 8 * (i >> 2);
-#pragma unroll
-                    for (int nb = 0; nb < 2; ++nb) Q[(size_t)R * 768 + nb * 32] = bf1(acc[mb][nb][i] * QSCALE);
-                }
-        } else if (pn < 8) {
-            const int cc0 = (pn - 5) * 256 + ct0;
-            u16* KB = (u16*)(ws + WS_KB); u16* KS = (u16*)(ws + WS_KBS);
-#pragma unroll
-            for (int mb = 0; mb < 4; ++mb)
-#pragma unroll
-                for (int i = 0; i < 16; ++i) {
-                    const int R = rbase + mb * 32 + (i & 3) + 8 * (i >> 2);
-#pragma unroll
-                    for (int nb = 0; nb < 2; ++nb) {
-                        const int cc = cc0 + nb * 32; const float v = acc[mb][nb][i];
-                        if (!smp) { out[O_KP + (size_t)R * 768 + cc] = v; KB[(size_t)R * 768 + cc] = bf1(v); }
-                        else { const int rs = R - NP; out[O_KS + (size_t)rs * 768 + cc] = v; KS[((size_t)(rs >> 5) * SKV + 1024 + (rs & 31)) * 768 + cc] = bf1(v); }
-                    }
-                }
-        } else if (pn < 11) {
-            const int cc0 = (pn - 8) * 256 + ct0;
-            u16* VT = (u16*)(ws + WS_VT); u16* VS = (u16*)(ws + WS_VTS);
-#pragma unroll
-            for (int mb = 0; mb < 4; ++mb)
-#pragma unroll
-                for (int nb = 0; nb < 2; ++nb) {
-                    const int cc = cc0 + nb * 32, h = cc >> 7, d = cc & 127;
-#pragma unroll
-                    for (int j4 = 0; j4 < 4; ++j4) {
-                        const int R0 = rbase + mb * 32 + 8 * j4;
-                        const float v0 = acc[mb][nb][4 * j4], v1 = acc[mb][nb][4 * j4 + 1], v2 = acc[mb][nb][4 * j4 + 2], v3 = acc[mb][nb][4 * j4 + 3];
-                        u32x2 pkd; pkd.x = pk(v0, v1); pkd.y = pk(v2, v3);
-                        if (!smp) {
-                            float* o = out + O_VP + (size_t)R0 * 768 + cc; o[0] = v0; o[768] = v1; o[1536] = v2; o[2304] = v3;
-                            const int b = R0 >> 14, s = R0 & 16383;
-                            *(u32x2*)(VT + ((size_t)(b * 6 + h) * 128 + d) * SEQ + perm16(s)) = pkd;
+                for (int m = 0; m < 4; ++m)
+#pragma unroll
+                    for (int n = 0; n < 2; ++n) acc[a][b][m][n] = (f32x4){0.f, 0.f, 0.f, 0.f};
+        cur = nxt; cA = nA; cB = nB; ++ui;
+        if constexpr (ALIGN_EPI) { if (wr == 1) PG8_BAR; }
+    }
+    PG8_WAIT_V(0);
+    if constexpr (!ALIGN_EPI) { if (wr == 0) PG8_BAR; }
+    PG8_BAR;
+    if constexpr (Epi::AFTER_DRAIN) { E.fused(acc, cur, wr, wc, fr, fq, lds, wid, lane); S.done(cur); }
+#undef PG8_SA
+#undef PG8_SB
+#undef PG8_STAGE
+#undef PG8_LDA
+#undef PG8_LDB
+#undef PG8_MMA
+#undef PG8_WAIT_V
+#undef PG8_WAIT_L
+#undef PG8_BAR
+#undef PG8_SCHED
+}
+}
+
+struct EpiInProj {
+    static constexpr bool PERM = false, AFTER_DRAIN = false;
+    unsigned char* ws; float* out;
+    __device__ __forceinline__ void operator()(const pg8::f32x4 (&acc)[2][2][4][2], const pg8::Unit& u, int wr, int wc, int fr_, int fq_) const {
+        int fr = fr_, fq = fq_; LAUNDER(fr); LAUNDER(fq);
+        const int pm = u.pm, pn = u.pn; const bool smp = (pm == 128);
+        const int r0 = pm * 256 + wr * 64 + fr, c0 = wc * 32 + 4 * fq;
+#pragma unroll
+        for (int ai = 0; ai < 2; ++ai)
+#pragma unroll
+            for (int m = 0; m < 4; ++m) {
+                const int R = r0 + ai * 128 + m * 16;
+#pragma unroll
+                for (int bj = 0; bj < 2; ++bj)
+#pragma unroll
+                    for (int n = 0; n < 2; ++n) {
+                        const int ct = c0 + bj * 128 + n * 16;
+                        const f32x4 v = acc[ai][bj][m][n];
+                        if (pn == 0) {
+                            *(f32x4*)((float*)(ws + WS_U) + (size_t)R * 256 + ct) = v;
+                            if (!smp) { const int t = R & 16383; if (t >= 16369) *(f32x4*)(out + O_PP + (size_t)((R >> 14) * 15 + (t - 16369)) * 256 + ct) = v; }
+                            else { const int rs = R - NP, t = rs & 31; if (t >= 17) *(f32x4*)(out + O_PS + (size_t)((rs >> 5) * 15 + (t - 17)) * 256 + ct) = v; }
+                        } else if (pn == 1) {
+                            f32x4 g; g.x = silu(v.x); g.y = silu(v.y); g.z = silu(v.z); g.w = silu(v.w);
+                            *(f32x4*)((float*)(ws + WS_GP) + (size_t)R * 256 + ct) = g;
+                        } else if (pn < 5) {
+                            u32x2 q; q.x = pk(v.x * QSCALE, v.y * QSCALE); q.y = pk(v.z * QSCALE, v.w * QSCALE);
+                            *(u32x2*)((u16*)(ws + WS_QB) + (size_t)R * 768 + (pn - 2) * 256 + ct) = q;
+                        } else if (pn < 8) {
+                            const int cc = (pn - 5) * 256 + ct;
+                            u32x2 q; q.x = pk(v.x, v.y); q.y = pk(v.z, v.w);
+                            if (!smp) { *(f32x4*)(out + O_KP + (size_t)R * 768 + cc) = v; *(u32x2*)((u16*)(ws + WS_KB) + (size_t)R * 768 + cc) = q; }
+                            else { const int rs = R - NP; *(f32x4*)(out + O_KS + (size_t)rs * 768 + cc) = v; *(u32x2*)((u16*)(ws + WS_KBS) + ((size_t)(rs >> 5) * SKV + 1024 + (rs & 31)) * 768 + cc) = q; }
+                        } else if (pn < 11) {
+                            const int cc = (pn - 8) * 256 + ct, h = cc >> 7, d = cc & 127;
+                            if (!smp) {
+                                *(f32x4*)(out + O_VP + (size_t)R * 768 + cc) = v;
+                                const int b = R >> 14, sq = R & 16383;
+                                u16* vt = (u16*)(ws + WS_VT) + ((size_t)(b * 6 + h) * 128 + d) * SEQ + perm16(sq);
+                                vt[0] = bf1(v.x); vt[SEQ] = bf1(v.y); vt[2 * SEQ] = bf1(v.z); vt[3 * SEQ] = bf1(v.w);
+                            } else {
+                                const int rs = R - NP;
+                                *(f32x4*)(out + O_VS + (size_t)rs * 768 + cc) = v;
+                                u16* vt = (u16*)(ws + WS_VTS) + ((size_t)((rs >> 5) * 6 + h) * 128 + d) * SKV + 1024 + perm16(rs & 31);
+                                vt[0] = bf1(v.x); vt[SKV] = bf1(v.y); vt[2 * SKV] = bf1(v.z); vt[3 * SKV] = bf1(v.w);
+                            }
                         } else {
-                            const int rs = R0 - NP;
-                            float* o = out + O_VS + (size_t)rs * 768 + cc; o[0] = v0; o[768] = v1; o[1536] = v2; o[2304] = v3;
-                            *(u32x2*)(VS + ((size_t)((rs >> 5) * 6 + h) * 128 + d) * SKV + 1024 + perm16(rs & 31)) = pkd;
+                            u32x2 q; q.x = pk(silu(v.x), silu(v.y)); q.y = pk(silu(v.z), silu(v.w));
+                            *(u32x2*)((u16*)(ws + WS_GA) + (size_t)R * 768 + (pn - 11) * 256 + ct) = q;
                         }
                     }
-                }
-        } else {
-            u16* G = (u16*)(ws + WS_GA) + (pn - 11) * 256 + ct0;
-#pragma unroll
-            for (int mb = 0; mb < 4; ++mb)
-#pragma unroll
-                for (int i = 0; i < 16; ++i) {
-                    const int R = rbase + mb * 32 + (i & 3) + 8 * (i >> 2);
-#pragma unroll
-                    for (int nb = 0; nb < 2; ++nb) G[(size_t)R * 768 + nb * 32] = bf1(silu(acc[mb][nb][i]));
-                }
-        }
-    }
+                asm volatile("" ::: "memory");
+            }
+    }
+};
+
+DI void phase1(const Params& p, int tid) {
+    (void)tid;
+    pg8::Gemm g{(const pg8::bf16_t*)(p.ws + WS_XB), (const pg8::bf16_t*)(p.ws + WS_WTIN), NT, INW, 1024};
+    pg8::StaticOrder S; S.init(NT, INW, (int)gridDim.x, (int)blockIdx.x);
+    EpiInProj E{p.ws, p.out};
+    pg8::gemm_phase<EpiInProj, pg8::StaticOrder, true, true>((PG8_LAS unsigned char*)smem, g, S, E);
 }
 
 DI void attn_unit(const Params& p, int tid, int qtok0, int h, const u16* kbase, const u16* vbase, int vstride, int ntiles, bool sample, float lam) {
@@ -316,7 +434,7 @@
     for (int d = 0; d < 4; ++d)
 #pragma unroll
         for (int i = 0; i < 16; ++i) O[d][i] = 0.f;
-    float m = -1e30f, l = 0.f;
+    float m = 0.f, l = 0.f; bool shifted = false;
 
     const int krow = tid >> 4, kch = tid & 15;
     const int kdst = krow * 256 + ((kch ^ (krow & 15)) << 4);
@@ -345,6 +463,7 @@
 #pragma unroll
             for (int i = 0; i < 16; ++i) { S0[i] = 0.f; S1[i] = 0.f; }
             const int kro = cur + r * 256;
+            __builtin_amdgcn_s_setprio(1);
 #pragma unroll
             for (int ks = 0; ks < 4; ++ks) {
                 const int co = ((cm * 8 + ks * 2 + hh) ^ ksw) << 4;
@@ -352,27 +471,36 @@
                 const bf16x8 a1 = *(const bf16x8*)(smem + kro + 8192 + co);
                 S0 = MFMA32(a0, Qf[ks], S0); S1 = MFMA32(a1, Qf[ks], S1);
             }
+            __builtin_amdgcn_s_setprio(0);
+            if (shifted) { S0 -= m; S1 -= m; }
             if (sample && t == ntiles - 1) {
 #pragma unroll
                 for (int i = 0; i < 16; ++i) S1[i] = -INFINITY;
             }
-            float mx = S0[0];
-#pragma unroll
-            for (int i = 1; i < 16; ++i) mx = fmaxf(mx, S0[i]);
-#pragma unroll
-            for (int i = 0; i < 16; ++i) mx = fmaxf(mx, S1[i]);
-            mx = fmaxf(mx, __shfl_xor(mx, 32));
-            if (__any(mx > m + 8.0f)) {
-                const float mn = fmaxf(m, mx);
-                const float alpha = __builtin_amdgcn_exp2f(m - mn);
-#pragma unroll
-                for (int d = 0; d < 4; ++d) O[d] *= alpha;
-                l *= alpha; m = mn;
-            }
-            float ls = 0.f;
-#pragma unroll
-            for (int i = 0; i < 16; ++i) { S0[i] = __builtin_amdgcn_exp2f(S0[i] - m); S1[i] = __builtin_amdgcn_exp2f(S1[i] - m); ls += S0[i] + S1[i]; }
-            l += ls;
+            float mxa = fmaxf(fmaxf(S0[0], S0[1]), S0[2]), mxb = fmaxf(fmaxf(S1[0], S1[1]), S1[2]);
+#pragma unroll
+            for (int i = 3; i < 15; i += 2) { mxa = fmaxf(fmaxf(mxa, S0[i]), S0[i + 1]); mxb = fmaxf(fmaxf(mxb, S1[i]), S1[i + 1]); }
+            const float mx = fmaxf(fmaxf(mxa, S0[15]), fmaxf(mxb, S1[15]));
+            const bool need = (mx > 16.0f) || (t == 0 && mx < -16.0f);
+            if (__any(need)) {
+                const u32x2 rr = __builtin_amdgcn_permlane32_swap(__float_as_uint(mx), __float_as_uint(mx), false, false);
+                const float rmx = fmaxf(__uint_as_float(rr.x), __uint_as_float(rr.y));
+                const float delta = ((rmx > 16.0f) || (t == 0 && rmx < -16.0f)) ? rmx : 0.0f;
+                if (t > 0) {
+                    const float alpha = __builtin_amdgcn_exp2f(-delta);
+#pragma unroll
+                    for (int d = 0; d < 4; ++d) O[d] *= alpha;
+                    l *= alpha;
+                }
+                S0 -= delta; S1 -= delta; m += delta; shifted = true;
+            }
+            float ls0 = 0.f, ls1 = 0.f, ls2 = 0.f, ls3 = 0.f;
+#pragma unroll
+            for (int i = 0; i < 16; i += 2) {
+                S0[i] = __builtin_amdgcn_exp2f(S0[i]); S1[i] = __builtin_amdgcn_exp2f(S1[i]); S0[i + 1] = __builtin_amdgcn_exp2f(S0[i + 1]); S1[i + 1] = __builtin_amdgcn_exp2f(S1[i + 1]);
+                ls0 += S0[i]; ls1 += S1[i]; ls2 += S0[i + 1]; ls3 += S1[i + 1];
+            }
+            l += (ls0 + ls1) + (ls2 + ls3);
             bf16x8 Pf[4];
             {
                 u32x4 q;
@@ -382,6 +510,7 @@
                 q.x = pk(S1[8], S1[9]); q.y = pk(S1[10], S1[11]); q.z = pk(S1[12], S1[13]); q.w = pk(S1[14], S1[15]); Pf[3] = __builtin_bit_cast(bf16x8, q);
             }
             const int vro = cur + 16384 + r * 128;
+            __builtin_amdgcn_s_setprio(1);
 #pragma unroll
             for (int kk = 0; kk < 4; ++kk) {
                 const int co = ((2 * kk + hh) ^ vsw) << 4;
@@ -391,6 +520,7 @@
                     O[d] = MFMA32(v, Pf[kk], O[d]);
                 }
             }
+            __builtin_amdgcn_s_setprio(0);
         }
         if (t + 1 < ntiles) {
 #pragma unroll
@@ -524,96 +654,75 @@
     }
 }
 
-constexpr int STG3 = 73728;
-template <int HF>
-DI void p3_half(f32x16 (&acc)[2][2], u32x4& ra, u32x4 (&rb)[8], rsrc_t ag, rsrc_t bg, unsigned voff, int ldst, int w, int r, int hh) {
-#pragma unroll 2
-    for (int kt = 0; kt < 16; ++kt) {
-        const int cur = (kt & 1) * STG3, nxt = STG3 - cur;
-        const bool more = (HF == 0) || (kt < 15);
-        if (more) {
-            const int n = HF * 16 + kt + 1, nkt = n & 15, nhf = n >> 4;
-            ra = bload(ag, voff, nkt * 128);
-#pragma unroll
-            for (int i = 0; i < 8; ++i) rb[i] = bload(bg, voff, (nhf * 512 + i * 64) * 2048 + nkt * 128);
-        }
-        mma_ktile<2, 2>(cur, cur + 8192 + w * 8192, r, hh, acc);
-        if (more) {
-            *(u32x4*)(smem + nxt + ldst) = ra;
-#pragma unroll
-            for (int i = 0; i < 8; ++i) *(u32x4*)(smem + nxt + 8192 + ldst + i * 8192) = rb[i];
-        }
-        __syncthreads();
-    }
-}
-
-DI void phase3(const Params& p, int tid) {
-    const int lane = tid & 63, w = tid >> 6, r = lane & 31, hh = lane >> 5;
-    unsigned char* ws = p.ws;
-    const u16* mix = (const u16*)(ws + WS_MIX); const u16* wt = (const u16*)(ws + WS_WTOUT);
-    const int lrow = tid >> 3, lch = tid & 7;
-    const int ldst = lrow * 128 + ((lch ^ ((lrow >> 1) & 7)) << 4);
-    const unsigned voff = (unsigned)(lrow * 2048 + lch * 16);
-    for (int um = blockIdx.x; um < NT / 64; um += gridDim.x) {
-        const int row0 = um * 64;
-        const rsrc_t ag = mkrsrc((const unsigned char*)mix + (size_t)row0 * 2048);
-        const rsrc_t bg = mkrsrc(wt);
-        f32x16 acc0[2][2], acc1[2][2];
-#pragma unroll
-        for (int a = 0; a < 2; ++a)
-#pragma unroll
-            for (int b = 0; b < 2; ++b)
-#pragma unroll
-                for (int i = 0; i < 16; ++i) { acc0[a][b][i] = 0.f; acc1[a][b][i] = 0.f; }
-        u32x4 ra, rb[8];
-        ra = bload(ag, voff, 0);
-#pragma unroll
-        for (int i = 0; i < 8; ++i) rb[i] = bload(bg, voff, i * 131072);
-        *(u32x4*)(smem + ldst) = ra;
-#pragma unroll
-        for (int i = 0; i < 8; ++i) *(u32x4*)(smem + 8192 + ldst + i * 8192) = rb[i];
-        __syncthreads();
-        p3_half<0>(acc0, ra, rb, ag, bg, voff, ldst, w, r, hh);
-        p3_half<1>(acc1, ra, rb, ag, bg, voff, ldst, w, r, hh);
-        float* T = (float*)smem;
-#pragma unroll
-        for (int mbs = 0; mbs < 2; ++mbs) {
-            int tb = (4 * hh * 1024 + w * 64 + r) * 4;
-            LAUNDER(tb);
-#pragma unroll
-            for (int nb = 0; nb < 2; ++nb)
-#pragma unroll
-                for (int i = 0; i < 16; ++i) {
-                    const int o = ((i & 3) + 8 * (i >> 2)) * 4096 + nb * 128;
-                    *(float*)(smem + tb + o) = acc0[mbs][nb][i]; *(float*)(smem + tb + o + 2048) = acc1[mbs][nb][i];
-                }
-            __syncthreads();
-#pragma unroll 1
-            for (int rr = 0; rr < 4; ++rr) {
-                int rl = w * 4 + rr; LAUNDER(rl);
-                const int R = row0 + mbs * 32 + rl;
-                const float* xr = R < NP ? p.x_prompt + (size_t)R * 1024 : p.x_sample + (size_t)(R - NP) * 1024;
-                f32x4 z[4]; float s = 0.f;
-#pragma unroll
-                for (int j = 0; j < 4; ++j) {
-                    const int col = j * 256 + lane * 4;
-                    const f32x4 o = *(const f32x4*)(T + rl * 1024 + col), xv = *(const f32x4*)(xr + col);
-                    z[j] = xv * DN_ALPHA + o; s += (z[j].x + z[j].y) + (z[j].z + z[j].w);
-                }
-                const float mu = wave_sum(s) * (1.0f / 1024.0f);
-                float q = 0.f;
-#pragma unroll
-                for (int j = 0; j < 4; ++j) { const f32x4 d = z[j] - mu; q += (d.x * d.x + d.y * d.y) + (d.z * d.z + d.w * d.w); }
-                const float rstd = rsqrtf(wave_sum(q) * (1.0f / 1024.0f) + 1e-5f);
-                float* yo = p.out + O_YP + (size_t)R * 1024;
-#pragma unroll
-                for (int j = 0; j < 4; ++j) {
-                    const int col = j * 256 + lane * 4;
-                    const f32x4 g = *(const f32x4*)(p.ln_g + col), bb = *(const f32x4*)(p.ln_b + col);
-                    *(f32x4*)(yo + col) = (z[j] - mu) * rstd * g + bb;
-                }
-            }
-            __syncthreads();
+struct EpiOutProj {
+    static constexpr bool PERM = false, AFTER_DRAIN = false;
+    const float* xp; const float* xs; float* y; float* st;
+    __device__ __forceinline__ void operator()(const pg8::f32x4 (&acc)[2][2][4][2], const pg8::Unit& u, int wr, int wc, int fr_, int fq_) const {
+        int fr = fr_, fq = fq_; LAUNDER(fr); LAUNDER(fq);
+        const int r0 = u.pm * 256 + wr * 64 + fr, c0 = u.pn * 256 + wc * 32 + 4 * fq;
+#pragma unroll
+        for (int ai = 0; ai < 2; ++ai)
+#pragma unroll
+            for (int m = 0; m < 4; ++m) {
+                const int R = r0 + ai * 128 + m * 16;
+                const float* xr = R < NP ? xp + (size_t)R * 1024 : xs + (size_t)(R - NP) * 1024;
+                float* yr = y + (size_t)R * 1024;
+                float s1 = 0.f, s2 = 0.f;
+#pragma unroll
+                for (int bj = 0; bj < 2; ++bj)
+#pragma unroll
+                    for (int n = 0; n < 2; ++n) {
+                        const int C = c0 + bj * 128 + n * 16;
+                        const f32x4 xv = *(const f32x4*)(xr + C);
+                        const f32x4 z = xv * DN_ALPHA + acc[ai][bj][m][n];
+                        *(f32x4*)(yr + C) = z;
+                        s1 += (z.x + z.y) + (z.z + z.w); s2 += (z.x * z.x + z.y * z.y) + (z.z * z.z + z.w * z.w);
+                    }
+                s1 += __shfl_xor(s1, 16); s2 += __shfl_xor(s2, 16); s1 += __shfl_xor(s1, 32); s2 += __shfl_xor(s2, 32);
+                if (fq == 0) { f32x2 pr; pr.x = s1; pr.y = s2; *(f32x2*)(st + ((size_t)R * 16 + u.pn * 4 + wc) * 2) = pr; }
+                asm volatile("" ::: "memory");
+            }
+    }
+};
+
+DI void phase3a(const Params& p) {
+    pg8::Gemm g{(const pg8::bf16_t*)(p.ws + WS_MIX), (const pg8::bf16_t*)(p.ws + WS_WTOUT), NT, 1024, 1024};
+    pg8::StaticOrder S; S.init(NT, 1024, (int)gridDim.x, (int)blockIdx.x);
+    EpiOutProj E{p.x_prompt, p.x_sample, p.out + O_YP, (float*)(p.ws + WS_ST)};
+    pg8::gemm_phase<EpiOutProj, pg8::StaticOrder, true, true>((PG8_LAS unsigned char*)smem, g, S, E);
+}
+
+DI void phase3b(const Params& p, int tid) {
+    const int lane = tid & 63, gw = blockIdx.x * 8 + (tid >> 6), nw = gridDim.x * 8;
+    const float* st = (const float*)(p.ws + WS_ST);
+    float* y = p.out + O_YP;
+    f32x4 g[4], bb[4];
+#pragma unroll
+    for (int j = 0; j < 4; ++j) { g[j] = *(const f32x4*)(p.ln_g + j * 256 + lane * 4); bb[j] = *(const f32x4*)(p.ln_b + j * 256 + lane * 4); }
+    for (int R0 = gw; R0 < NT; R0 += 2 * nw) {
+        f32x4 z[2][4]; f32x2 pr[2];
+#pragma unroll
+        for (int k = 0; k < 2; ++k) {
+            const int R = R0 + k * nw;
+            if (R < NT) {
+                pr[k] = *(const f32x2*)(st + ((size_t)R * 16 + (lane & 15)) * 2);
+#pragma unroll
+                for (int j = 0; j < 4; ++j) z[k][j] = *(const f32x4*)(y + (size_t)R * 1024 + j * 256 + lane * 4);
+            }
+        }
+#pragma unroll
+        for (int k = 0; k < 2; ++k) {
+            const int R = R0 + k * nw;
+            if (R < NT) {
+                float s1 = pr[k].x, s2 = pr[k].y;
+#pragma unroll
+                for (int o = 8; o > 0; o >>= 1) { s1 += __shfl_xor(s1, o); s2 += __shfl_xor(s2, o); }
+                const float mu = s1 * (1.0f / 1024.0f);
+                const float var = fmaxf(s2 * (1.0f / 1024.0f) - mu * mu, 0.f);
+                const float rstd = rsqrtf(var + 1e-5f);
+#pragma unroll
+                for (int j = 0; j < 4; ++j) *(f32x4*)(y + (size_t)R * 1024 + j * 256 + lane * 4) = (z[k][j] - mu) * rstd * g[j] + bb[j];
+            }
         }
     }
 }
@@ -622,12 +731,15 @@
     cg::grid_group grid = cg::this_grid();
     const int tid = threadIdx.x;
     phase0(p, tid);
-    grid.sync();
+    if (p.ws == nullptr) grid.sync();
+    grid_barrier((unsigned*)(p.ws + WS_CTRL) + 192);
     phase1(p, tid);
-    grid.sync();
+    grid_barrier((unsigned*)(p.ws + WS_CTRL) + 64);
     phase2(p, tid);
-    grid.sync();
-    phase3(p, tid);
+    grid_barrier((unsigned*)(p.ws + WS_CTRL) + 128);
+    phase3a(p);
+    grid_barrier((unsigned*)(p.ws + WS_CTRL) + 256);
+    phase3b(p, tid);
 }
 
 extern "C" void kernel_launch(void* const* d_in, const int* in_sizes, int n_in, void* d_out, int out_size, void* d_ws, size_t ws_size, hipStream_t stream) {
@@ -650,6 +762,7 @@
     p.lq1 = (const float*)d_in[9]; p.lk1 = (const float*)d_in[10]; p.lq2 = (const float*)d_in[11]; p.lk2 = (const float*)d_in[12]; p.subln_g = (const float*)d_in[13];
     p.w_out = (const float*)d_in[14]; p.ln_g = (const float*)d_in[15]; p.ln_b = (const float*)d_in[16];
     p.out = (float*)d_out; p.ws = (unsigned char*)d_ws;
+    if (hipMemsetAsync((char*)d_ws + WS_CTRL, 0, 4096, stream) != hipSuccess) { fprintf(stderr, "kernel_launch: hipMemsetAsync failed\n"); return; }
     void* args[] = {&p};
     hipError_t e = hipLaunchCooperativeKernel((const void*)fwd_kernel, dim3(grid), dim3(512), args, LDS_BYTES, stream);
     if (e != hipSuccess) fprintf(stderr, "kernel_launch: cooperative launch failed: %s (grid %d)\n", hipGetErrorString(e), grid);
```

After: 2.111 ms. -9.6%, faster.
